# Optimization experiments

Hardware: AMD Instinct MI355X
Metric: run time of the kernel (lower is better)

The kernel has to match this reference:

```python
"""One layer of a chunk-causal hybrid streaming-encoder trunk.

Per layer (sandwich RMSNorm + adaLN shift/scale/gate from conditioning c on every sub-layer):
  x += 1/2 * gate1 * postnorm(SwiGLU_1(mod(prenorm(x))))           macaron half-step FFN
  x +=       gate2 * postnorm(W_out [norm(gMLP-SGU group) ; norm(FoX group)])
  x += 1/2 * gate3 * postnorm(SwiGLU_2(mod(prenorm(x))))           macaron half-step FFN
The token-mixing sub-layer uses ONE combined input projection whose columns are partitioned
between the two head groups (spatial-gating channel groups, forgetting-attention heads), and
ONE output projection over their concatenated outputs.

Inputs:  x (BATCH, SEQ, D_MODEL) float32, c (BATCH, D_MODEL) float32, per-layer parameters
         stacked along a leading DEPTH axis.
Output:  (BATCH, SEQ, D_MODEL).
"""
import jax, jax.numpy as jnp
from jax import lax

D_MODEL = 1024
BATCH = 8
SEQ = 4096
DEPTH = 1

CHUNK = 64
D_MIX = D_MODEL
D_A = D_MIX // 2
D_B = D_MIX - D_A
H_A = 8
DH_A = D_A // H_A
H_B = 8
DH_B = D_B // H_B
SGU_BLOCK = 128
Q_BLOCK = 128
D_FF = 2816
N_SUB = 3
OFF_Z_A = 0
OFF_Q = 2 * D_A
OFF_K = OFF_Q + D_B
OFF_V = OFF_K + D_B
OFF_F = OFF_V + D_B
N_IN = OFF_F + H_B
EPS = 1e-6
NEG_INF = -1e30


def rms_norm(x, g):
    xf = x.astype(jnp.float32)
    y = xf * lax.rsqrt(jnp.mean(xf * xf, axis=-1, keepdims=True) + EPS)
    return (y * g.astype(jnp.float32)).astype(x.dtype)


def layer_norm(x, g, b):
    xf = x.astype(jnp.float32)
    mu = jnp.mean(xf, axis=-1, keepdims=True)
    xc = xf - mu
    y = xc * lax.rsqrt(jnp.mean(xc * xc, axis=-1, keepdims=True) + EPS)
    return (y * g.astype(jnp.float32) + b.astype(jnp.float32)).astype(x.dtype)


def modulate(x, g_pre, shift, scale):
    return rms_norm(x, g_pre) * (1 + scale[:, None, :]) + shift[:, None, :]


def swiglu(h, w_gate, w_up, w_down):
    return (jax.nn.silu(h @ w_gate) * (h @ w_up)) @ w_down


def spatial_gating(z, ln_g, ln_b, w_s, b_s):
    """gMLP spatial gating unit, chunk-causal. z (B,S,2*D_A) -> (B,S,D_A)."""
    b_, s_, _ = z.shape
    z = jax.nn.gelu(z)
    u, v = z[..., :D_A], z[..., D_A:]
    v = layer_norm(v, ln_g, ln_b)
    v = v.reshape(b_, s_ // SGU_BLOCK, SGU_BLOCK, H_A, DH_A)
    pos = jnp.arange(SGU_BLOCK)
    mask = (pos[None, :] // CHUNK) <= (pos[:, None] // CHUNK)
    w = jnp.where(mask[None], w_s, jnp.zeros((), w_s.dtype))
    gate = jnp.einsum('hij,bnjhc->bnihc', w, v) + b_s.T[None, None, :, :, None]
    return u * gate.reshape(b_, s_, D_A)


def forgetting_attention(q, k, v, log_f):
    """FoX attention. q,k,v (B,H,S,Dh); log_f (B,H,S) float32. Per-frame causal."""
    s_ = q.shape[2]
    cum = jnp.cumsum(log_f, axis=-1)
    scale = DH_B ** -0.5
    outs = []
    for blk in range(s_ // Q_BLOCK):
        q0 = blk * Q_BLOCK
        q1 = q0 + Q_BLOCK
        logits = jnp.einsum('bhqd,bhkd->bhqk', q[:, :, q0:q1], k[:, :, :q1]).astype(jnp.float32) * scale
        logits = logits + cum[:, :, q0:q1, None] - cum[:, :, None, :q1]
        qpos = q0 + jnp.arange(Q_BLOCK)
        kpos = jnp.arange(q1)
        logits = jnp.where(kpos[None, :] <= qpos[:, None], logits, NEG_INF)
        p = jax.nn.softmax(logits, axis=-1).astype(v.dtype)
        outs.append(jnp.einsum('bhqk,bhkd->bhqd', p, v[:, :, :q1]))
    return jnp.concatenate(outs, axis=2)


def hybrid_mixer(h, w_in, sgu_ln_g, sgu_ln_b, sgu_w, sgu_b, fox_b_f, gnorm_a_g, gnorm_b_g, w_out):
    """Parallel head groups: h (B,S,D) -> (B,S,D)."""
    b_, s_, _ = h.shape
    proj = h @ w_in
    y_a = spatial_gating(proj[..., OFF_Z_A:OFF_Q], sgu_ln_g, sgu_ln_b, sgu_w, sgu_b)

    def heads(t):
        return t.reshape(b_, s_, H_B, DH_B).transpose(0, 2, 1, 3)

    q = heads(proj[..., OFF_Q:OFF_K])
    k = heads(proj[..., OFF_K:OFF_V])
    v = heads(proj[..., OFF_V:OFF_F])
    log_f = jax.nn.log_sigmoid(proj[..., OFF_F:N_IN].astype(jnp.float32)
                               + fox_b_f.astype(jnp.float32)).transpose(0, 2, 1)
    y_b = forgetting_attention(q, k, v, log_f).transpose(0, 2, 1, 3).reshape(b_, s_, D_B)
    y = jnp.concatenate([rms_norm(y_a, gnorm_a_g), rms_norm(y_b, gnorm_b_g)], axis=-1)
    return y @ w_out


def setup_inputs(seed: int = 0) -> dict:
    key = jax.random.key(seed)
    ks = jax.random.split(key, 20)
    f32 = jnp.float32
    n = lambda k, shape, s: jax.random.normal(k, shape, f32) * s
    return {
        'x': n(ks[0], (BATCH, SEQ, D_MODEL), 1.0),
        'c': n(ks[1], (BATCH, D_MODEL), 1.0),
        'w_ada': n(ks[2], (DEPTH, D_MODEL, N_SUB * 3 * D_MODEL), 0.1 * D_MODEL ** -0.5),
        'b_ada': n(ks[3], (DEPTH, N_SUB * 3 * D_MODEL), 0.01),
        'norm_pre_g': 1.0 + n(ks[4], (DEPTH, N_SUB, D_MODEL), 0.02),
        'norm_post_g': 1.0 + n(ks[5], (DEPTH, N_SUB, D_MODEL), 0.02),
        'ffn_w_gate': n(ks[6], (DEPTH, 2, D_MODEL, D_FF), D_MODEL ** -0.5),
        'ffn_w_up': n(ks[7], (DEPTH, 2, D_MODEL, D_FF), D_MODEL ** -0.5),
        'ffn_w_down': n(ks[8], (DEPTH, 2, D_FF, D_MODEL), D_FF ** -0.5),
        'w_in': n(ks[9], (DEPTH, D_MODEL, N_IN), D_MODEL ** -0.5),
        'sgu_ln_g': 1.0 + n(ks[10], (DEPTH, D_A), 0.02),
        'sgu_ln_b': n(ks[11], (DEPTH, D_A), 0.02),
        'sgu_w': n(ks[12], (DEPTH, H_A, SGU_BLOCK, SGU_BLOCK), SGU_BLOCK ** -0.5),
        'sgu_b': 1.0 + n(ks[13], (DEPTH, H_A, SGU_BLOCK), 0.02),
        'fox_b_f': 2.0 + n(ks[14], (DEPTH, H_B), 0.5),
        'gnorm_a_g': 1.0 + n(ks[15], (DEPTH, D_A), 0.02),
        'gnorm_b_g': 1.0 + n(ks[16], (DEPTH, D_B), 0.02),
        'w_out': n(ks[17], (DEPTH, D_MIX, D_MODEL), D_MIX ** -0.5),
    }


def reference(x, c, w_ada, b_ada, norm_pre_g, norm_post_g, ffn_w_gate, ffn_w_up, ffn_w_down,
              w_in, sgu_ln_g, sgu_ln_b, sgu_w, sgu_b, fox_b_f, gnorm_a_g, gnorm_b_g, w_out):
    b_ = x.shape[0]
    for l in range(DEPTH):
        mod = (jax.nn.silu(c) @ w_ada[l] + b_ada[l]).reshape(b_, N_SUB, 3, D_MODEL)
        shift, scale, gate = mod[:, :, 0], mod[:, :, 1], mod[:, :, 2]

        h = modulate(x, norm_pre_g[l, 0], shift[:, 0], scale[:, 0])
        h = swiglu(h, ffn_w_gate[l, 0], ffn_w_up[l, 0], ffn_w_down[l, 0])
        x = x + 0.5 * (1 + gate[:, 0, None, :]) * rms_norm(h, norm_post_g[l, 0])

        h = modulate(x, norm_pre_g[l, 1], shift[:, 1], scale[:, 1])
        h = hybrid_mixer(h, w_in[l], sgu_ln_g[l], sgu_ln_b[l], sgu_w[l], sgu_b[l], fox_b_f[l],
                         gnorm_a_g[l], gnorm_b_g[l], w_out[l])
        x = x + (1 + gate[:, 1, None, :]) * rms_norm(h, norm_post_g[l, 1])

        h = modulate(x, norm_pre_g[l, 2], shift[:, 2], scale[:, 2])
        h = swiglu(h, ffn_w_gate[l, 1], ffn_w_up[l, 1], ffn_w_down[l, 1])
        x = x + 0.5 * (1 + gate[:, 2, None, :]) * rms_norm(h, norm_post_g[l, 2])
    return x
```

## Files before the change

kernel.hip:

```cpp
#include <hip/hip_runtime.h>
#include <hip/hip_cooperative_groups.h>
#include <hip/hip_bf16.h>
#include <cstdio>
#include <cstdint>
#include <cmath>
namespace cg = cooperative_groups;
__device__ __forceinline__ int otid() { int t = threadIdx.x; asm volatile("" : "+v"(t)); return t; }
namespace pg8 {
#define PG8_LAS __attribute__((address_space(3)))
typedef unsigned short bf16_t;
typedef short bf16x8 __attribute__((ext_vector_type(8)));
typedef float f32x4 __attribute__((ext_vector_type(4)));
typedef unsigned u32x4 __attribute__((ext_vector_type(4)));
constexpr int BM = 256, BK = 64, HALF = 128, HTB = HALF * BK * 2  , STAGE_BYTES = 8 * HTB, NXCD = 8, WGM = 8;

__host__ __device__ __forceinline__ int lds_byte(int r, int c) { const int st = (r >> 4) * 2 + (c >> 5), rr = r & 15, cc = c & 31, ob = rr * 64 + cc * 2; return st * 1024 + (ob ^ (((ob >> 9) & 1) << 5)); }
__host__ __device__ __forceinline__ void stage_rc(int b, int& R, int& C) { const int st = b / 1024, sb = b % 1024, swz = sb ^ (((sb >> 9) & 1) << 5); R = (st >> 1) * 16 + swz / 64; C = (st & 1) * 32 + (swz % 64) / 2; }
__host__ __device__ __forceinline__ int perm32(int rho) { const int n = rho >> 4, i = rho & 15; return 8 * (i >> 2) + 4 * n + (i & 3); }

struct Unit { int pm, pn; };
struct Gemm { const bf16_t* A; const bf16_t* Bt; int M, N, K; };

struct StaticOrder {
    int nM, nN, nwg, G, c;
    __host__ __device__ void init(int M, int N, int G_, int c_) { nM = M / BM; nN = N / BM; nwg = nM * nN; G = G_; c = c_; }
    __host__ __device__ bool next(int i, Unit& u) const {
        const long L = (long)i * G + c; if (L >= nwg) return false;
        int wgid = (int)L; { const int q = nwg / NXCD, r = nwg % NXCD, xcd = wgid % NXCD, off = wgid / NXCD; wgid = (xcd < r ? xcd * (q + 1) : r * (q + 1) + (xcd - r) * q) + off; }
        const int nig = WGM * nN, gid = wgid / nig, fm = gid * WGM, gsz = (nM - fm) < WGM ? (nM - fm) : WGM;
        u.pm = fm + ((wgid % nig) % gsz); u.pn = (wgid % nig) / gsz; return true;
    }
    __device__ __forceinline__ void a_ready(const Unit&) const {}
    __device__ __forceinline__ void done(const Unit&) const {}
};

__device__ __forceinline__ unsigned cvt_pk_bf16(float lo, float hi) { unsigned r; asm volatile("v_cvt_pk_bf16_f32 %0, %1, %2" : "=v"(r) : "v"(lo), "v"(hi)); return r; }
typedef float f32x2 __attribute__((ext_vector_type(2)));
__device__ __forceinline__ float fast_sigmoid(float t) { return __builtin_amdgcn_rcpf(1.0f + __builtin_amdgcn_exp2f(-1.4426950408889634f * t)); }
struct EpiSwiGLU {
    static constexpr bool PERM = true, AFTER_DRAIN = false;
    bf16_t* O; int ldc;
    __device__ __forceinline__ void operator()(const f32x4 (&acc)[2][2][4][2], const Unit& u, int wr, int wc, int fr, int fq) const {
        const int row0 = u.pm * BM + wr * 64 + fr; const int col0 = u.pn * HALF + wc * 32 + 8 * fq;
#pragma unroll
        for (int ai = 0; ai < 2; ++ai)
#pragma unroll
            for (int m = 0; m < 4; ++m) { bf16_t* rowp = O + (size_t)(row0 + ai * HALF + m * 16) * ldc + col0;
                float o[8];
#pragma unroll
                for (int n = 0; n < 2; ++n)
#pragma unroll
                    for (int e = 0; e < 4; ++e) { const float g = acc[ai][0][m][n][e], up = acc[ai][1][m][n][e]; o[n * 4 + e] = g * fast_sigmoid(g) * up; }
                u32x4 w; w.x = cvt_pk_bf16(o[0], o[1]); w.y = cvt_pk_bf16(o[2], o[3]); w.z = cvt_pk_bf16(o[4], o[5]); w.w = cvt_pk_bf16(o[6], o[7]);
                *(u32x4*)rowp = w; }
    }
};
struct EpiBf16Ss {
    static constexpr bool PERM = true, AFTER_DRAIN = false;
    bf16_t* O; int ldc; float* ss; int M;
    __device__ __forceinline__ void operator()(const f32x4 (&acc)[2][2][4][2], const Unit& u, int wr, int wc, int fr, int fq) const {
        const int row0 = u.pm * BM + wr * 64 + fr; const int col0 = u.pn * BM + wc * 32 + 8 * fq;
        float* ssp = ss + (size_t)(u.pn * 4 + wc) * M;
#pragma unroll
        for (int ai = 0; ai < 2; ++ai)
#pragma unroll
            for (int m = 0; m < 4; ++m) { const int row = row0 + ai * HALF + m * 16; bf16_t* rowp = O + (size_t)row * ldc + col0; float q = 0.f;
#pragma unroll
                for (int bj = 0; bj < 2; ++bj) { const f32x4 v0 = acc[ai][bj][m][0], v1 = acc[ai][bj][m][1];
                    q += (v0[0] * v0[0] + v0[1] * v0[1]) + (v0[2] * v0[2] + v0[3] * v0[3]) + (v1[0] * v1[0] + v1[1] * v1[1]) + (v1[2] * v1[2] + v1[3] * v1[3]);
                    u32x4 w; w.x = cvt_pk_bf16(v0[0], v0[1]); w.y = cvt_pk_bf16(v0[2], v0[3]); w.z = cvt_pk_bf16(v1[0], v1[1]); w.w = cvt_pk_bf16(v1[2], v1[3]);
                    *(u32x4*)(rowp + bj * HALF) = w; }
                q += __shfl_xor(q, 16); q += __shfl_xor(q, 32);
                if (fq == 0) ssp[row] = q; }
    }
};
struct EpiMixIn {
    static constexpr bool PERM = true, AFTER_DRAIN = false;
    bf16_t* ZG; bf16_t* Q; size_t qkv_stride; float qscale;
    __device__ __forceinline__ void operator()(const f32x4 (&acc)[2][2][4][2], const Unit& u, int wr, int wc, int fr, int fq) const {
        const int row0 = u.pm * BM + wr * 64 + fr;
        bf16_t* base; int ldc, colt; float sc = 1.f; const bool gelu = u.pn < 4;
        if (u.pn < 4) { base = ZG; ldc = 1024; colt = u.pn * BM; }
        else { const int t = (u.pn - 4) >> 1; base = Q + (size_t)t * qkv_stride; ldc = 512; colt = ((u.pn - 4) & 1) * BM; if (t == 0) sc = qscale; }
        const int col0 = colt + wc * 32 + 8 * fq;
#pragma unroll
        for (int ai = 0; ai < 2; ++ai)
#pragma unroll
            for (int m = 0; m < 4; ++m) { bf16_t* rowp = base + (size_t)(row0 + ai * HALF + m * 16) * ldc + col0;
#pragma unroll
                for (int bj = 0; bj < 2; ++bj) { float o[8];
#pragma unroll
                    for (int n = 0; n < 2; ++n)
#pragma unroll
                        for (int e = 0; e < 4; ++e) { float x = acc[ai][bj][m][n][e];
                            if (gelu) { const float t = 1.5957691216057308f * (x + 0.044715f * x * x * x); x = x * fast_sigmoid(t); } else x *= sc;
                            o[n * 4 + e] = x; }
                    u32x4 w; w.x = cvt_pk_bf16(o[0], o[1]); w.y = cvt_pk_bf16(o[2], o[3]); w.z = cvt_pk_bf16(o[4], o[5]); w.w = cvt_pk_bf16(o[6], o[7]);
                    *(u32x4*)(rowp + bj * HALF) = w; } }
    }
};

template <class Epi, class Sched, bool ALIGN_EPI = false, bool SP2 = false>
__device__ __forceinline__ void gemm_phase(PG8_LAS unsigned char* lds, const Gemm g, const Sched& S, const Epi& E) {
    const int tid = otid(), wid = __builtin_amdgcn_readfirstlane(tid >> 6), lane = tid & 63, wr = wid >> 2, wc = wid & 3, fr = lane & 15, fq = lane >> 4;
    const int K = g.K, nt = K / BK;
    unsigned voffA[2], voffB[2];
#pragma unroll
    for (int i = 0; i < 2; ++i) { int R, C; stage_rc(tid * 16 + i * 8192, R, C); const int Rb = Epi::PERM ? ((R & ~31) + perm32(R & 31)) : R;
        voffA[i] = (unsigned)(R * K + C) * 2u; voffB[i] = (unsigned)(Rb * K + C) * 2u; }
    const size_t kstep = (size_t)(BK * 2);
    const size_t hstep = (size_t)HALF * K * 2;
    const size_t tstep = 2 * hstep;
    const unsigned ldsw = (unsigned)wid * 1024u;
    const int aoff = lds_byte(wr * 64 + fr, fq * 8), boff = lds_byte(wc * 32 + fr, fq * 8);
#define PG8_SA(b, h) (((b) * 2 + (h)) * HTB)
#define PG8_SB(b, h) ((4 + (b) * 2 + (h)) * HTB)
#define PG8_STAGE(bufoff, gbase, voff) do { _Pragma("unroll") for (int _i = 0; _i < 2; ++_i) \
        __builtin_amdgcn_global_load_lds((const unsigned*)((const char*)(gbase) + (voff)[_i]), (PG8_LAS unsigned*)(lds + (bufoff) + ldsw + _i * 8192), 16, 0, 0); } while (0)
#define PG8_LDA(dst, b, h) do { _Pragma("unroll") for (int m = 0; m < 4; ++m) _Pragma("unroll") for (int k = 0; k < 2; ++k) dst[m][k] = *(const PG8_LAS bf16x8*)(lds + PG8_SA(b, h) + aoff + m * 2048 + k * 1024); } while (0)
#define PG8_LDB(dst, b, h) do { _Pragma("unroll") for (int n = 0; n < 2; ++n) _Pragma("unroll") for (int k = 0; k < 2; ++k) dst[n][k] = *(const PG8_LAS bf16x8*)(lds + PG8_SB(b, h) + boff + n * 2048 + k * 1024); } while (0)
#define PG8_MMA(ai, bj, At, Bt) do { __builtin_amdgcn_s_setprio(1); _Pragma("unroll") for (int m = 0; m < 4; ++m) _Pragma("unroll") for (int n = 0; n < 2; ++n) _Pragma("unroll") for (int k = 0; k < 2; ++k) \
        acc[ai][bj][m][n] = __builtin_amdgcn_mfma_f32_16x16x32_bf16(Bt[n][k], At[m][k], acc[ai][bj][m][n], 0, 0, 0); __builtin_amdgcn_s_setprio(0); } while (0)
#define PG8_WAIT_V(n) asm volatile("s_waitcnt vmcnt(" #n ")" ::: "memory")
#define PG8_WAIT_L(n) asm volatile("s_waitcnt lgkmcnt(" #n ")" ::: "memory")
#define PG8_BAR __builtin_amdgcn_s_barrier()
#define PG8_SCHED __builtin_amdgcn_sched_barrier(0)
    Unit cur, nxt; int ui = 0;
    if (!S.next(0, cur)) return;
    f32x4 acc[2][2][4][2];
#pragma unroll
    for (int a = 0; a < 2; ++a)
#pragma unroll
        for (int b = 0; b < 2; ++b)
#pragma unroll
            for (int m = 0; m < 4; ++m)
#pragma unroll
                for (int n = 0; n < 2; ++n) acc[a][b][m][n] = (f32x4){0.f, 0.f, 0.f, 0.f};
    bf16x8 At[4][2], B0[2][2], B1[2][2];
    const char* cA = (const char*)g.A + (size_t)cur.pm * tstep; const char* cB = (const char*)g.Bt + (size_t)cur.pn * tstep;
    S.a_ready(cur);
    if constexpr (SP2) {
        PG8_STAGE(PG8_SB(0, 0), cB, voffB); PG8_STAGE(PG8_SB(0, 1), cB + hstep, voffB); PG8_STAGE(PG8_SA(0, 0), cA, voffA); PG8_STAGE(PG8_SA(0, 1), cA + hstep, voffA);
        if (wr == 1) PG8_BAR;
        PG8_WAIT_V(2); PG8_BAR;
        PG8_STAGE(PG8_SB(1, 0), cB + kstep, voffB); PG8_STAGE(PG8_SA(1, 0), cA + kstep, voffA); PG8_STAGE(PG8_SB(1, 1), cB + hstep + kstep, voffB);
        PG8_WAIT_V(6); PG8_BAR;
    } else {
        PG8_STAGE(PG8_SB(0, 0), cB, voffB); PG8_STAGE(PG8_SA(0, 0), cA, voffA); PG8_STAGE(PG8_SB(0, 1), cB + hstep, voffB); PG8_STAGE(PG8_SA(0, 1), cA + hstep, voffA);
        if (wr == 1) PG8_BAR;
        PG8_WAIT_V(4); PG8_BAR;
        PG8_STAGE(PG8_SB(1, 0), cB + kstep, voffB); PG8_STAGE(PG8_SA(1, 0), cA + kstep, voffA); PG8_STAGE(PG8_SB(1, 1), cB + hstep + kstep, voffB);
        PG8_WAIT_V(6); PG8_BAR;
    }
    for (;;) {
        const bool has_next = S.next(ui + 1, nxt);
        const char* nA = has_next ? (const char*)g.A + (size_t)nxt.pm * tstep : cA; const char* nB = has_next ? (const char*)g.Bt + (size_t)nxt.pn * tstep : cB;
        for (int t = 0; t < nt; t += 2) {
            const bool last = (t == nt - 2);
            const char* a1 = cA + (size_t)(t + 1) * kstep;
            const char* a2 = last ? nA : cA + (size_t)(t + 2) * kstep; const char* b2 = last ? nB : cB + (size_t)(t + 2) * kstep;
            const char* a3 = a2 + kstep; const char* b3 = b2 + kstep;
            if (last && has_next) S.a_ready(nxt);
            if constexpr (SP2) {
            PG8_LDB(B0, 0, 0); PG8_LDB(B1, 0, 1); PG8_SCHED; PG8_LDA(At, 0, 0); PG8_STAGE(PG8_SA(1, 1), a1 + hstep, voffA);
            PG8_WAIT_V(8); PG8_WAIT_L(0); PG8_BAR; PG8_MMA(0, 0, At, B0); PG8_MMA(0, 1, At, B1); PG8_BAR; PG8_SCHED;
            PG8_LDA(At, 0, 1); PG8_STAGE(PG8_SB(0, 0), b2, voffB); PG8_STAGE(PG8_SB(0, 1), b2 + hstep, voffB); PG8_STAGE(PG8_SA(0, 0), a2, voffA);
            PG8_WAIT_V(8); PG8_WAIT_L(0); PG8_BAR; PG8_MMA(1, 0, At, B0); PG8_MMA(1, 1, At, B1); PG8_BAR; PG8_SCHED;
            PG8_LDB(B0, 1, 0); PG8_LDB(B1, 1, 1); PG8_SCHED; PG8_LDA(At, 1, 0); PG8_STAGE(PG8_SA(0, 1), a2 + hstep, voffA);
            PG8_WAIT_V(8); PG8_WAIT_L(0); PG8_BAR; PG8_MMA(0, 0, At, B0); PG8_MMA(0, 1, At, B1); PG8_BAR; PG8_SCHED;
            PG8_LDA(At, 1, 1); PG8_STAGE(PG8_SB(1, 0), b3, voffB); PG8_STAGE(PG8_SB(1, 1), b3 + hstep, voffB); PG8_STAGE(PG8_SA(1, 0), a3, voffA);
            PG8_WAIT_V(8); PG8_WAIT_L(0); PG8_BAR; PG8_MMA(1, 0, At, B0); PG8_MMA(1, 1, At, B1); PG8_BAR; PG8_SCHED;
            } else {
            PG8_LDB(B0, 0, 0); PG8_SCHED; PG8_LDA(At, 0, 0); PG8_STAGE(PG8_SA(1, 1), a1 + hstep, voffA);
            PG8_WAIT_L(8); PG8_BAR; PG8_WAIT_L(0); PG8_MMA(0, 0, At, B0); PG8_BAR; PG8_SCHED;
            PG8_LDB(B1, 0, 1); PG8_STAGE(PG8_SB(0, 0), b2, voffB);
            PG8_BAR; PG8_WAIT_L(0); PG8_MMA(0, 1, At, B1); PG8_BAR;
            PG8_LDA(At, 0, 1); PG8_STAGE(PG8_SA(0, 0), a2, voffA);
            PG8_BAR; PG8_WAIT_L(0); PG8_MMA(1, 0, At, B0); PG8_BAR; PG8_SCHED;
            PG8_STAGE(PG8_SB(0, 1), b2 + hstep, voffB);
            PG8_WAIT_V(6); PG8_BAR; PG8_MMA(1, 1, At, B1); PG8_BAR;
            PG8_LDB(B0, 1, 0); PG8_SCHED; PG8_LDA(At, 1, 0); PG8_STAGE(PG8_SA(0, 1), a2 + hstep, voffA);
            PG8_WAIT_L(8); PG8_BAR; PG8_WAIT_L(0); PG8_MMA(0, 0, At, B0); PG8_BAR; PG8_SCHED;
            PG8_LDB(B1, 1, 1); PG8_STAGE(PG8_SB(1, 0), b3, voffB);
            PG8_BAR; PG8_WAIT_L(0); PG8_MMA(0, 1, At, B1); PG8_BAR;
            PG8_LDA(At, 1, 1); PG8_STAGE(PG8_SA(1, 0), a3, voffA);
            PG8_BAR; PG8_WAIT_L(0); PG8_MMA(1, 0, At, B0); PG8_BAR; PG8_SCHED;
            PG8_STAGE(PG8_SB(1, 1), b3 + hstep, voffB);
            PG8_WAIT_V(6); PG8_BAR; PG8_MMA(1, 1, At, B1); PG8_BAR;
            }
        }
        if constexpr (ALIGN_EPI) { if (wr == 0) PG8_BAR; }
        if constexpr (!Epi::AFTER_DRAIN) { E(acc, cur, wr, wc, fr, fq); S.done(cur); }
        if (!has_next) break;
#pragma unroll
        for (int a = 0; a < 2; ++a)
#pragma unroll
            for (int b = 0; b < 2; ++b)
#pragma unroll
                for (int m = 0; m < 4; ++m)
#pragma unroll
                    for (int n = 0; n < 2; ++n) acc[a][b][m][n] = (f32x4){0.f, 0.f, 0.f, 0.f};
        cur = nxt; cA = nA; cB = nB; ++ui;
        if constexpr (ALIGN_EPI) { if (wr == 1) PG8_BAR; }
    }
    PG8_WAIT_V(0);
    if constexpr (!ALIGN_EPI) { if (wr == 0) PG8_BAR; }
    PG8_BAR;
    if constexpr (Epi::AFTER_DRAIN) { E.fused(acc, cur, wr, wc, fr, fq, lds, wid, lane); S.done(cur); }
#undef PG8_SA
#undef PG8_SB
#undef PG8_STAGE
#undef PG8_LDA
#undef PG8_LDB
#undef PG8_MMA
#undef PG8_WAIT_V
#undef PG8_WAIT_L
#undef PG8_BAR
#undef PG8_SCHED
}
}

#ifndef PG8_SP2
#define PG8_SP2 true
#endif
#ifndef PG8_ALIGN
#define PG8_ALIGN true
#endif
#include <hip/hip_bf16.h>
#include <cmath>
namespace attn_body {
using bf16=__hip_bfloat16;
using bf16x8=__attribute__((ext_vector_type(8)))short;
using s16x4=__attribute__((ext_vector_type(4)))short;
using f32x16=__attribute__((ext_vector_type(16)))float;
using u32x4=__attribute__((ext_vector_type(4)))unsigned;
using u32x2=__attribute__((ext_vector_type(2)))unsigned;
constexpr int BATCH=8,NHEAD=8,SEQ=4096,D=64,DM=NHEAD*D,OPITCH=1024;
constexpr int NW=8,QBLK=32,QB=QBLK*NW,KVBLK=64,NQB=SEQ/QB;
constexpr int ATTN_PITCH=DM, ATTN_UNIT_ROWS=QB;
__device__ __forceinline__ int crow(int r,int hi){return (r&3)+8*(r>>2)+4*hi;}
#define SBAR() __builtin_amdgcn_sched_barrier(0)
__device__ __forceinline__ void cmask(f32x16&p0,f32x16&p1,int jb,int qrel,int hi){
  const float NEG=-INFINITY; int kb=64*jb+4*hi;
  #pragma unroll
  for(int r=0;r<16;++r){int kv=kb+(r&3)+8*(r>>2); if(kv>qrel)p0[r]=NEG; if(kv+32>qrel)p1[r]=NEG;}
}

constexpr int NSLOT=3, SLOTB=8192;
constexpr int LDS_K=0, LDS_V=NSLOT*SLOTB, LDS_WS=2*NSLOT*SLOTB, LDS_OST=LDS_WS+NW*64*4, LDS_BIAS=LDS_OST+NW*4096, LDS_BYTES=LDS_BIAS+SEQ*8;
constexpr float C2=0.125f*1.4426950408889634f;
__device__ __forceinline__ void glds16(const void*gsrc,unsigned lds_dst){unsigned keep;
  asm volatile("s_mov_b32 %0, m0\n\ts_mov_b32 m0, %2\n\ts_nop 0\n\tglobal_load_lds_dwordx4 %1, off\n\ts_mov_b32 m0, %0":"=&s"(keep):"v"(gsrc),"s"(lds_dst):"memory");}
__device__ __forceinline__ float max3f(float a,float b,float c){float r;asm("v_max3_f32 %0, %1, %2, %3":"=v"(r):"v"(a),"v"(b),"v"(c));return r;}
__device__ __forceinline__ float max2f(float a,float b){float r;asm("v_max_f32_e32 %0, %1, %2":"=v"(r):"v"(a),"v"(b));return r;}
__device__ __forceinline__ float fadd_s(float a,float b){float r;asm("v_add_f32_e32 %0, %1, %2":"=v"(r):"v"(a),"v"(b));return r;}
__device__ __forceinline__ float fsub_s(float a,float b){float r;asm("v_sub_f32_e32 %0, %1, %2":"=v"(r):"v"(a),"v"(b));return r;}
typedef float f32x2_t __attribute__((ext_vector_type(2))); typedef __bf16 bf16x2_t __attribute__((ext_vector_type(2)));
__device__ __forceinline__ unsigned cvtpk_s(float lo,float hi){f32x2_t v={lo,hi};bf16x2_t b=__builtin_convertvector(v,bf16x2_t);return __builtin_bit_cast(unsigned,b);}
#define WAIT_BAR(N) asm volatile("s_waitcnt vmcnt(" #N ") lgkmcnt(0)\n\ts_barrier":::"memory")

__device__ __forceinline__ void qkt(f32x16&p0,f32x16&p1,const char*Kslot,const bf16x8*qr,const f32x16&negm,int r32,int hi,bf16x8 kx0,bf16x8 kx1,bf16x8 qx){
  const char*kb=Kslot+hi*1024+r32*16;
  p0=__builtin_amdgcn_mfma_f32_32x32x16_bf16(kx0,qx,negm,0,0,0);p1=__builtin_amdgcn_mfma_f32_32x32x16_bf16(kx1,qx,negm,0,0,0);
  #pragma unroll
  for(int d0=0;d0<4;++d0){
    const bf16x8 b0=*reinterpret_cast<const bf16x8*>(kb+d0*2048);
    const bf16x8 b1=*reinterpret_cast<const bf16x8*>(kb+d0*2048+512);
    p0=__builtin_amdgcn_mfma_f32_32x32x16_bf16(b0,qr[d0],p0,0,0,0);p1=__builtin_amdgcn_mfma_f32_32x32x16_bf16(b1,qr[d0],p1,0,0,0);}
}
typedef __attribute__((address_space(3))) const char* lds_cptr;
typedef short v4i16_t __attribute__((ext_vector_type(4)));
__device__ __forceinline__ void kload8(bf16x8*kf,lds_cptr kp){
  kf[0]=*(const __attribute__((address_space(3))) bf16x8*)(kp);      kf[1]=*(const __attribute__((address_space(3))) bf16x8*)(kp+512);
  kf[2]=*(const __attribute__((address_space(3))) bf16x8*)(kp+2048); kf[3]=*(const __attribute__((address_space(3))) bf16x8*)(kp+2560);
  kf[4]=*(const __attribute__((address_space(3))) bf16x8*)(kp+4096); kf[5]=*(const __attribute__((address_space(3))) bf16x8*)(kp+4608);
  kf[6]=*(const __attribute__((address_space(3))) bf16x8*)(kp+6144); kf[7]=*(const __attribute__((address_space(3))) bf16x8*)(kp+6656);
}
__device__ __forceinline__ void kload2(bf16x8*kf,lds_cptr kp,int j){ kf[2*j]=*(const __attribute__((address_space(3))) bf16x8*)(kp+j*2048); kf[2*j+1]=*(const __attribute__((address_space(3))) bf16x8*)(kp+j*2048+512); }
__device__ __forceinline__ s16x4 vtr(lds_cptr p){ return __builtin_bit_cast(s16x4,__builtin_amdgcn_ds_read_tr16_b64_v4i16((__attribute__((address_space(3))) v4i16_t*)p)); }
__device__ __forceinline__ float rowmax(const f32x16&p0,const f32x16&p1){
  float a=max3f(p0[0],p0[1],p1[0]),b=max3f(p0[2],p0[3],p1[1]);a=max3f(a,p1[2],p1[3]);
  #pragma unroll
  for(int r=4;r<16;r+=4){a=max3f(a,p0[r],p0[r+1]);b=max3f(b,p0[r+2],p0[r+3]);a=max3f(a,p1[r],p1[r+1]);b=max3f(b,p1[r+2],p1[r+3]);}
  const float m=max2f(a,b);
  auto rr=__builtin_amdgcn_permlane32_swap(__float_as_uint(m),__float_as_uint(m),false,false);
  return max2f(__uint_as_float(rr[0]),__uint_as_float(rr[1]));
}
__device__ __forceinline__ void pv(f32x16*o,int vb,bf16x8 pa0,bf16x8 pa1,bf16x8 pa2,bf16x8 pa3){
  #pragma unroll
  for(int d0=0;d0<2;++d0){s16x4 lo[4],hi[4];
    #pragma unroll
    for(int ks=0;ks<4;++ks){
      asm volatile("ds_read_b64_tr_b16 %0,%1 offset:%c2":"=&v"(lo[ks]):"v"(vb),"i"(d0*4096+ks*1024):"memory");
      asm volatile("ds_read_b64_tr_b16 %0,%1 offset:%c2":"=&v"(hi[ks]):"v"(vb),"i"(d0*4096+ks*1024+512):"memory");}
    asm volatile("s_waitcnt lgkmcnt(0)":::"memory");SBAR();
    #define PK(k) (bf16x8){lo[k][0],lo[k][1],lo[k][2],lo[k][3],hi[k][0],hi[k][1],hi[k][2],hi[k][3]}
    o[d0]=__builtin_amdgcn_mfma_f32_32x32x16_bf16(pa0,PK(0),o[d0],0,0,0);
    o[d0]=__builtin_amdgcn_mfma_f32_32x32x16_bf16(pa1,PK(1),o[d0],0,0,0);
    o[d0]=__builtin_amdgcn_mfma_f32_32x32x16_bf16(pa2,PK(2),o[d0],0,0,0);
    o[d0]=__builtin_amdgcn_mfma_f32_32x32x16_bf16(pa3,PK(3),o[d0],0,0,0);
    #undef PK
  }
}

#ifndef ATTN_STORE16
#define ATTN_STORE16(p,v) (*(u32x4*)(p)=(v))
#endif
template<int THRL> __device__ __forceinline__ void attn_unit(int b,int h,int qb,const bf16*Q,const bf16*__restrict__ K,const bf16*__restrict__ V,bf16*O,const float*__restrict__ cum2,float*ssb,char*shm){
  const int tid=otid(),lane=tid&63,r32=lane&31,hi=lane>>5; const int wid=__builtin_amdgcn_readfirstlane(tid>>6);
  const long rowbase=(long)b*SEQ; const int q0=qb*QB;
  const bf16*Qw=Q+(rowbase+q0+wid*QBLK)*DM+h*D;
  const bf16*Kh=K+rowbase*DM+h*D,*Vh=V+rowbase*DM+h*D;
  const lds_cptr shm3=(lds_cptr)shm;
  const unsigned lds0=(unsigned)(uintptr_t)shm;
  float*wsf=(float*)(shm+LDS_WS)+wid*64;
  const bf16*ksrc=Kh+(long)lane*DM+wid*8;
  const bf16*vsrc=Vh+(long)(16*(wid&3)+(lane>>2))*DM+(wid>>2)*32+(lane&3)*8;
  const unsigned kdst=lds0+LDS_K+wid*1024, vdst=lds0+LDS_V+wid*1024;
  #define DMA_K(t,slot) glds16(ksrc+(long)(t)*KVBLK*DM,(unsigned)__builtin_amdgcn_readfirstlane(kdst+(slot)))
  #define DMA_V(t,slot) glds16(vsrc+(long)(t)*KVBLK*DM,(unsigned)__builtin_amdgcn_readfirstlane(vdst+(slot)))
  const int vb0=(int)(lds0+LDS_V)+((lane>>4)&1)*32+(lane&3)*8+(4*hi+((lane&15)>>2))*64;
  const char*Kbase=shm+LDS_K; bf16x8 kf[8];
  const lds_cptr kp0=shm3+LDS_K+hi*1024+r32*16; const lds_cptr vp0=shm3+LDS_V+((lane>>4)&1)*32+(lane&3)*8+(4*hi+((lane&15)>>2))*64;
  const int NT=(q0+QB)/KVBLK;
  { const float*cumh=cum2+(long)(b*NHEAD+h)*SEQ; const float cref=cumh[q0];
    for(int i=tid;i<q0+QB;i+=NW*64){ const float x=cref-cumh[i]; const unsigned u1=__float_as_uint(x)&0xffff0000u; const float r1=x-__uint_as_float(u1);
      const unsigned u2=__float_as_uint(r1)&0xffff0000u; const float r2=r1-__uint_as_float(u2); const unsigned u3=__float_as_uint(r2)&0xffff0000u;
      u32x2 w; w.x=(u1>>16)|u2; w.y=u3>>16; *(__attribute__((address_space(3))) u32x2*)(shm3+LDS_BIAS+i*8)=w; } }
  const lds_cptr bp0=shm3+LDS_BIAS+r32*8;
  bf16x8 qx; { const u32x4 t=(hi==0)?(u32x4){0x3F803F80u,0x00003F80u,0u,0u}:(u32x4){0u,0u,0u,0u}; qx=__builtin_bit_cast(bf16x8,t); }
  #define BIASLD(t,which) ({ const u32x2 w_=*(const __attribute__((address_space(3))) u32x2*)(bp0+(t)*512+(which)*256); const u32x4 t_=(u32x4){w_.x,w_.y,0u,0u}; __builtin_bit_cast(bf16x8,t_); })
  DMA_K(0,0);DMA_V(0,0);DMA_K(1,SLOTB);
  bf16x8 qr[4];
  #pragma unroll
  for(int d0=0;d0<4;++d0)qr[d0]=*reinterpret_cast<const bf16x8*>(&Qw[(long)r32*DM+d0*16+hi*8]);
  float mhat=0.f,l_reg=0.f;f32x16 o[2];o[0]=f32x16{};o[1]=f32x16{};f32x16 negm=f32x16{};asm volatile("":"+v"(negm));
  const int qrel=wid*QBLK+r32;
  #define CMASK(P0,P1,t) do{int jb_=(t)-(NT-4); if(jb_>=0)cmask(P0,P1,jb_,qrel,hi);}while(0)
  bool resc=false;
  #define START(P0,P1) do{ const float rm=rowmax(P0,P1); resc=false; \
    { const float dl=rm; mhat=fadd_s(mhat,dl); \
      _Pragma("unroll") for(int r=0;r<16;++r){P0[r]=fsub_s(P0[r],dl);P1[r]=fsub_s(P1[r],dl);} \
      _Pragma("unroll") for(int r=0;r<16;++r)negm[r]=-mhat; asm volatile("":"+v"(negm)); } \
    _Pragma("unroll") for(int r=0;r<16;++r)P0[r]=__builtin_amdgcn_exp2f(P0[r]); }while(0)
  #define RESC() do{ if(resc){ asm volatile("s_waitcnt lgkmcnt(0)":::"memory"); \
      _Pragma("unroll") for(int d_=0;d_<2;++d_) _Pragma("unroll") for(int r=0;r<16;++r)o[d_][r]*=wsf[crow(r,hi)]; } }while(0)
  f32x16 pA0,pA1,pB0,pB1;
  int sl_prev=0,sl_cur=0,sl_next=SLOTB;
  #define ROT() do{sl_prev=sl_cur;sl_cur=sl_next;sl_next=(sl_next==(NSLOT-1)*SLOTB)?0:sl_next+SLOTB;}while(0)
  DMA_K(2,2*SLOTB);
  WAIT_BAR(3);
  qkt(pA0,pA1,Kbase,qr,negm,r32,hi,BIASLD(0,0),BIASLD(0,1),qx);asm volatile("s_nop 15\n\ts_nop 7":"+v"(pA0),"+v"(pA1));CMASK(pA0,pA1,0);
  START(pA0,pA1);
  _Pragma("unroll") for(int r=0;r<16;++r)pA1[r]=__builtin_amdgcn_exp2f(pA1[r]);
  WAIT_BAR(0);
  DMA_K(3,0);DMA_V(1,SLOTB);
  ROT();
  kload8(kf,kp0+sl_cur);
  WAIT_BAR(2);
  s16x4 vlo[8],vhi[8]; u32x4 pw0,pw1,pw2,pw3;
  #define PKW(P,B) cvtpk_s(P[B],P[B+1])
  #define PAF(k) __builtin_bit_cast(bf16x8,pw##k)
  #define VFR(i) (bf16x8){vlo[i][0],vlo[i][1],vlo[i][2],vlo[i][3],vhi[i][0],vhi[i][1],vhi[i][2],vhi[i][3]}
  #define PIN(x) asm volatile("":"+v"(x))
  #define MX3(a,b,c) __builtin_fmaxf(__builtin_fmaxf((a),(b)),(c))
  #define GAPA(MF,A0,A1,A2,A3,W0,W1,PW) do{ MF; sacc+=A0; sacc+=A1; sacc+=A2; sacc+=A3; PIN(sacc); W0; W1; PIN(PW); SBAR(); }while(0)
  #define EX(v) __builtin_amdgcn_exp2f(v)
  #define GAPB(MF,X,B) do{ MF; X[B]=EX(X[B]); X[B+1]=EX(X[B+1]); X[B+2]=EX(X[B+2]); X[B+3]=EX(X[B+3]); PIN(X); SBAR(); }while(0)
  #define VRD(i) do{ vlo[i]=vtr(vp_+(((i)>>2)*4096+((i)&3)*1024)); vhi[i]=vtr(vp_+(((i)>>2)*4096+((i)&3)*1024+512)); }while(0)
  #define KRD(G,j) do{ if(G){ kload2(kf,kp0+sl_next,j); SBAR(); } }while(0)
  #define STEP(C0,C1,P0,P1,t,GK,GV,GL) do{ SBAR(); \
    const lds_cptr vp_=vp0+sl_prev; \
    C0=__builtin_amdgcn_mfma_f32_32x32x16_bf16(kbx0,qx,negm,0,0,0); C1=__builtin_amdgcn_mfma_f32_32x32x16_bf16(kbx1,qx,negm,0,0,0); SBAR(); \
    VRD(0); SBAR(); float sacc=(P0[0]+P0[1]); \
    GAPA(C0=__builtin_amdgcn_mfma_f32_32x32x16_bf16(kf[0],qr[0],C0,0,0,0), P0[2],P0[3],P0[4],P0[5],     pw0[0]=PKW(P0,0), pw0[1]=PKW(P0,2), pw0); \
    VRD(4); SBAR(); GAPA(C1=__builtin_amdgcn_mfma_f32_32x32x16_bf16(kf[1],qr[0],C1,0,0,0), P0[6],P0[7],P0[8],P0[9],     pw0[2]=PKW(P0,4), pw0[3]=PKW(P0,6), pw0); \
    VRD(1); SBAR(); GAPA(C0=__builtin_amdgcn_mfma_f32_32x32x16_bf16(kf[2],qr[1],C0,0,0,0),   P0[10],P0[11],P0[12],P0[13], pw1[0]=PKW(P0,8), pw1[1]=PKW(P0,10), pw1); \
    VRD(5); SBAR(); GAPA(C1=__builtin_amdgcn_mfma_f32_32x32x16_bf16(kf[3],qr[1],C1,0,0,0),   P0[14],P0[15],P1[0],P1[1],   pw1[2]=PKW(P0,12),pw1[3]=PKW(P0,14), pw1); \
    VRD(2); SBAR(); GAPA(C0=__builtin_amdgcn_mfma_f32_32x32x16_bf16(kf[4],qr[2],C0,0,0,0),   P1[2],P1[3],P1[4],P1[5],     pw2[0]=PKW(P1,0), pw2[1]=PKW(P1,2), pw2); \
    VRD(6); SBAR(); GAPA(C1=__builtin_amdgcn_mfma_f32_32x32x16_bf16(kf[5],qr[2],C1,0,0,0),   P1[6],P1[7],P1[8],P1[9],     pw2[2]=PKW(P1,4), pw2[3]=PKW(P1,6), pw2); \
    VRD(3); SBAR(); GAPA(C0=__builtin_amdgcn_mfma_f32_32x32x16_bf16(kf[6],qr[3],C0,0,0,0),   P1[10],P1[11],P1[12],P1[13], pw3[0]=PKW(P1,8), pw3[1]=PKW(P1,10), pw3); \
    VRD(7); SBAR(); GAPA(C1=__builtin_amdgcn_mfma_f32_32x32x16_bf16(kf[7],qr[3],C1,0,0,0),   P1[14],P1[15],0.f,0.f,       pw3[2]=PKW(P1,12),pw3[3]=PKW(P1,14), pw3); \
    l_reg+=sacc; \
    if(GK){DMA_K((t)+3,sl_cur);} if(GV){DMA_V((t)+1,sl_next);} \
    CMASK(C0,C1,t); \
    { float a=MX3(C0[0],C0[1],C1[0]),b=MX3(C0[2],C0[3],C1[1]); a=MX3(a,C1[2],C1[3]); \
      _Pragma("unroll") for(int r=4;r<16;r+=4){a=MX3(a,C0[r],C0[r+1]);b=MX3(b,C0[r+2],C0[r+3]);a=MX3(a,C1[r],C1[r+1]);b=MX3(b,C1[r+2],C1[r+3]);} \
      float rm=__builtin_fmaxf(a,b); { auto rr=__builtin_amdgcn_permlane32_swap(__float_as_uint(rm),__float_as_uint(rm),false,false); rm=__builtin_fmaxf(__uint_as_float(rr[0]),__uint_as_float(rr[1])); } \
      resc=false; \
      if(__builtin_expect(__any(rm>(float)THRL),0)){ const float dl=__builtin_fmaxf(rm,0.f); mhat+=dl; \
        _Pragma("unroll") for(int r=0;r<16;++r){C0[r]-=dl;C1[r]-=dl;} \
        _Pragma("unroll") for(int r=0;r<16;++r)negm[r]=-mhat; asm volatile("":"+v"(negm)); \
        const float f=__builtin_amdgcn_exp2f(-dl); l_reg*=f; if(hi==0)wsf[r32]=f; resc=true; } } \
    SBAR(); \
    GAPB(o[0]=__builtin_amdgcn_mfma_f32_32x32x16_bf16(PAF(0),VFR(0),o[0],0,0,0), C0,0); \
    GAPB(o[1]=__builtin_amdgcn_mfma_f32_32x32x16_bf16(PAF(0),VFR(4),o[1],0,0,0), C0,4); \
    KRD(GL,0); GAPB(o[0]=__builtin_amdgcn_mfma_f32_32x32x16_bf16(PAF(1),VFR(1),o[0],0,0,0), C0,8); \
    KRD(GL,1); GAPB(o[1]=__builtin_amdgcn_mfma_f32_32x32x16_bf16(PAF(1),VFR(5),o[1],0,0,0), C0,12); \
    KRD(GL,2); GAPB(o[0]=__builtin_amdgcn_mfma_f32_32x32x16_bf16(PAF(2),VFR(2),o[0],0,0,0), C1,0); \
    KRD(GL,3); GAPB(o[1]=__builtin_amdgcn_mfma_f32_32x32x16_bf16(PAF(2),VFR(6),o[1],0,0,0), C1,4); \
    GAPB(o[0]=__builtin_amdgcn_mfma_f32_32x32x16_bf16(PAF(3),VFR(3),o[0],0,0,0), C1,8); \
    GAPB(o[1]=__builtin_amdgcn_mfma_f32_32x32x16_bf16(PAF(3),VFR(7),o[1],0,0,0), C1,12); \
    if(GL){ kbx0=BIASLD((t)+1,0); kbx1=BIASLD((t)+1,1); } \
    }while(0)
  int t=1; bf16x8 kbx0=BIASLD(1,0),kbx1=BIASLD(1,1);
  #undef CMASK
  #define CMASK(P0,P1,t) do{}while(0)
  for(;t+5<NT;t+=2){
    STEP(pB0,pB1,pA0,pA1,t,true,true,true);     WAIT_BAR(2); RESC(); ROT();
    STEP(pA0,pA1,pB0,pB1,t+1,true,true,true);   WAIT_BAR(2); RESC(); ROT();
  }
  #undef CMASK
  #define CMASK(P0,P1,t) do{int jb_=(t)-(NT-4); if(jb_>=0)cmask(P0,P1,jb_,qrel,hi);}while(0)
  #define ENDW(tt) do{ if((tt)+3<NT){WAIT_BAR(2);} else if((tt)+2<NT){WAIT_BAR(1);} else {WAIT_BAR(0);} }while(0)
  for(;t+1<NT;t+=2){
    STEP(pB0,pB1,pA0,pA1,t,(t+3<NT),(t+1<NT),(t+1<NT));       ENDW(t);   RESC(); ROT();
    STEP(pA0,pA1,pB0,pB1,t+1,(t+4<NT),(t+2<NT),(t+2<NT));     ENDW(t+1); RESC(); ROT();
  }
  STEP(pB0,pB1,pA0,pA1,NT-1,false,false,false); RESC();
  { float sacc=pB0[0]+pB0[1]; _Pragma("unroll") for(int r=2;r<16;++r)sacc+=pB0[r]; _Pragma("unroll") for(int r=0;r<16;++r)sacc+=pB1[r]; l_reg+=sacc;
    pw0=(u32x4){PKW(pB0,0),PKW(pB0,2),PKW(pB0,4),PKW(pB0,6)};pw1=(u32x4){PKW(pB0,8),PKW(pB0,10),PKW(pB0,12),PKW(pB0,14)};pw2=(u32x4){PKW(pB1,0),PKW(pB1,2),PKW(pB1,4),PKW(pB1,6)};pw3=(u32x4){PKW(pB1,8),PKW(pB1,10),PKW(pB1,12),PKW(pB1,14)};
    SBAR(); pv(o,vb0+sl_cur,PAF(0),PAF(1),PAF(2),PAF(3)); }
  #undef PKW
  #undef PAF
  #undef VFR
  #undef PIN
  #undef MX3
  #undef GAPA
  #undef GAPB
  #undef EX
  #undef VRD
  #undef KRD
  #undef STEP
  #undef ENDW
  {auto rr=__builtin_amdgcn_permlane32_swap(__float_as_uint(l_reg),__float_as_uint(l_reg),false,false);l_reg=__uint_as_float(rr[0])+__uint_as_float(rr[1]);}
  if(hi==0)wsf[32+r32]=l_reg;asm volatile("s_waitcnt lgkmcnt(0)":::"memory");
  float rli[16];
  #pragma unroll
  for(int r=0;r<16;++r)rli[r]=__builtin_amdgcn_rcpf(wsf[32+crow(r,hi)]);
  bf16*Ow=O+(rowbase+q0+wid*QBLK)*OPITCH+h*D; float*ssw=ssb+(long)h*(BATCH*SEQ)+rowbase+q0+wid*QBLK;
  { bf16*stg=(bf16*)(shm+LDS_OST)+wid*2048;
    #pragma unroll
    for(int r=0;r<16;++r){const int orow=crow(r,hi);
      #pragma unroll
      for(int d0=0;d0<2;++d0)stg[orow*64+d0*32+r32]=__float2bfloat16(o[d0][r]*rli[r]);}
    asm volatile("s_waitcnt lgkmcnt(0)":::"memory");
    #pragma unroll
    for(int i=0;i<4;++i){const int row=i*8+(lane>>3),ch=lane&7; const u32x4 v=*(const u32x4*)(stg+row*64+ch*8); ATTN_STORE16(Ow+(long)row*OPITCH+ch*8,v);
      float q=0.f;
      #pragma unroll
      for(int e=0;e<4;++e){const float lo=__uint_as_float(v[e]<<16),hi2=__uint_as_float(v[e]&0xffff0000u); q+=lo*lo+hi2*hi2;}
      q+=__shfl_xor(q,1);q+=__shfl_xor(q,2);q+=__shfl_xor(q,4); if(ch==0)ssw[row]=q;} }
  asm volatile("s_waitcnt lgkmcnt(0)\n\ts_barrier":::"memory");
  #undef DMA_K
  #undef DMA_V
  #undef BIASLD
  #undef CMASK
  #undef START
  #undef RESC
  #undef ROT
}
constexpr int ATTN_LDS_BYTES=LDS_BYTES;
struct AttnTensors { const bf16* Q; const bf16* K; const bf16* V; bf16* O; const float* cum2; float* ssb; };
struct AttnUnit { int bh; int qb; };
struct StaticOrder {
  int vcu;
  __device__ __forceinline__ explicit StaticOrder(int grid,int block):vcu((block%8)*(grid/8)+block/8){}
  __device__ __forceinline__ bool next(int i,AttnUnit&u)const{ if(i>=4||vcu>=256)return false; const int s=vcu&3; u.bh=vcu>>2; u.qb=(i==0)?s:(i==1)?7-s:(i==2)?8+s:15-s; return true; }
  __device__ __forceinline__ void a_ready(const AttnUnit&)const{}
  __device__ __forceinline__ void done(const AttnUnit&)const{}
};
template<class Sched,int THRL=8> __device__ __forceinline__ void attn_phase(char*lds,const AttnTensors&T,const Sched&S){
  AttnUnit u;
  for(int i=0;S.next(i,u);++i){ S.a_ready(u); attn_unit<THRL>(u.bh/NHEAD,u.bh%NHEAD,u.qb,T.Q,T.K,T.V,T.O,T.cum2,T.ssb,lds); S.done(u); }
}
#undef SBAR
#undef WAIT_BAR
}
constexpr int NWAVES = 8;
constexpr int BATCH = 8, SEQ = 4096, DM_ = 1024, DFF = 2816, NIN = 2568, DA = 512, HA = 8, HB = 8;
constexpr int M = BATCH * SEQ;
constexpr float EPS = 1e-6f;
constexpr size_t MiB = 1u << 20;
constexpr size_t WS_MOD = 0;
constexpr size_t WS_LOGF = 1 * MiB;
constexpr size_t WS_CUM = 2 * MiB;
constexpr size_t WS_SS = 3 * MiB;
constexpr size_t WS_SSA = 5 * MiB;
constexpr size_t WS_SSB = 6 * MiB;
constexpr size_t WS_WGU0 = 8 * MiB;
constexpr size_t WS_WGU1 = 20 * MiB;
constexpr size_t WS_WD0 = 32 * MiB;
constexpr size_t WS_WD1 = 38 * MiB;
constexpr size_t WS_WIN = 44 * MiB;
constexpr size_t WS_WOUT = 50 * MiB;
constexpr size_t WS_H = 64 * MiB;
constexpr size_t WS_HD = 128 * MiB;
constexpr size_t WS_ACT = 192 * MiB;
constexpr size_t WS_ZG = 192 * MiB;
constexpr size_t WS_Q = 256 * MiB, WS_K = 288 * MiB, WS_V = 320 * MiB;
constexpr size_t WS_Y = 352 * MiB;
constexpr size_t WS_END = 416 * MiB;
static_assert(WS_ACT + (size_t)M * DFF * 2 <= WS_END && WS_Y + (size_t)M * 1024 * 2 <= WS_END, "ws map");
constexpr int LDS_BYTES = 147456;
constexpr int LDS_BARST = LDS_BYTES - 64;
constexpr size_t WS_CTL = 7 * MiB, CTL_BYTES = 16384;

#define GAS __attribute__((address_space(1)))
#define LAS __attribute__((address_space(3)))
typedef unsigned short bf16;
typedef unsigned v4u __attribute__((ext_vector_type(4)));
typedef unsigned v2u __attribute__((ext_vector_type(2)));
typedef float f32x4 __attribute__((ext_vector_type(4)));
typedef short bf16x8 __attribute__((ext_vector_type(8)));
#define LDS_WAIT() asm volatile("s_waitcnt lgkmcnt(0)" ::: "memory")
__device__ __forceinline__ unsigned f2bf(float f) { unsigned u = __builtin_bit_cast(unsigned, f); return (u + 0x7fffu + ((u >> 16) & 1u)) >> 16; }
__device__ __forceinline__ unsigned pk2(float lo, float hi) { return f2bf(lo) | (f2bf(hi) << 16); }
__device__ __forceinline__ float bf_lo(unsigned w) { return __builtin_bit_cast(float, w << 16); }
__device__ __forceinline__ float bf_hi(unsigned w) { return __builtin_bit_cast(float, w & 0xffff0000u); }
__device__ __forceinline__ float wave_sum(float v) {
#pragma unroll
    for (int o = 1; o < 64; o <<= 1) v += __shfl_xor(v, o);
    return v;
}

#define XB_TMO      128
#define XB_XCNT(j)  (256  + 64 * (j))
#define XB_XSUB(j)  (1280 + 64 * (j))
#define XB_XGEN(j)  (2304 + 64 * (j))
#define XB_TOP      3328
#define XB_TOPGEN   3392
#define XCD_BAR_WORDS 3456
#define XB_SPIN_CAP (1u << 18)

__device__ __forceinline__ unsigned xb_ld(unsigned* p)              { return __hip_atomic_load(p, __ATOMIC_RELAXED, __HIP_MEMORY_SCOPE_AGENT); }
__device__ __forceinline__ unsigned xb_add(unsigned* p, unsigned v) { return __hip_atomic_fetch_add(p, v, __ATOMIC_RELAXED, __HIP_MEMORY_SCOPE_AGENT); }
__device__ __forceinline__ unsigned xb_xcc_id() { return (unsigned)__builtin_amdgcn_s_getreg((3 << 11) | 20) & 0xFu; }
#define XB_SPIN(cond, bar) do { unsigned _sp = 0; while (cond) { __builtin_amdgcn_s_sleep(1); \
    if ((++_sp & 255u) == 0u) { if (xb_ld(&(bar)[XB_TMO])) break; if (_sp > XB_SPIN_CAP) { atomicAdd(&(bar)[XB_TMO], 1u); break; } } } } while (0)

struct XcdBarrier {
    unsigned* bar; unsigned x;
    volatile LAS unsigned* st;
};

__device__ __forceinline__ XcdBarrier xcd_barrier_post(unsigned* bar, volatile LAS unsigned* st) {
    XcdBarrier b; b.bar = bar; b.x = xb_xcc_id(); b.st = st;
    if (threadIdx.x == 0) (void)xb_add(&bar[XB_XCNT(b.x)], 1u);
    return b;
}
__device__ __forceinline__ void xcd_barrier_complete(unsigned* bar, unsigned x, unsigned& nloc, unsigned& nx) {
    const unsigned G = gridDim.x * gridDim.y * gridDim.z;
    unsigned sum, cnt, mine, sp = 0u;
    for (;;) {
        sum = 0u; cnt = 0u; mine = 0u;
#pragma unroll
        for (unsigned j = 0; j < 16; ++j) { const unsigned c = xb_ld(&bar[XB_XCNT(j)]); sum += c; cnt += (c > 0u) ? 1u : 0u; mine = (j == x) ? c : mine; }
        if (sum == G) break;
        __builtin_amdgcn_s_sleep(1);
        if ((++sp & 255u) == 0u) { if (xb_ld(&bar[XB_TMO])) break; if (sp > XB_SPIN_CAP) { atomicAdd(&bar[XB_TMO], 1u); break; } }
    }
    nloc = mine > 0u ? mine : 1u; nx = cnt > 0u ? cnt : 1u;
}

__device__ __forceinline__ void xcd_barrier(const XcdBarrier& b) {
    asm volatile("s_waitcnt vmcnt(0)" ::: "memory");
    __syncthreads();
    if (threadIdx.x == 0) {
        unsigned* bar = b.bar;
        __builtin_amdgcn_s_waitcnt(0);
        unsigned nloc = b.st[0], nx = b.st[1];
        if (nloc == 0u) { xcd_barrier_complete(bar, b.x, nloc, nx); b.st[0] = nloc; b.st[1] = nx; }
        const unsigned old = xb_add(&bar[XB_XSUB(b.x)], 1u);
        const unsigned gen = old / nloc;
        if (old + 1u == (gen + 1u) * nloc) {
            __builtin_amdgcn_fence(__ATOMIC_RELEASE, "agent");
            asm volatile("s_waitcnt vmcnt(0)" ::: "memory");
            const unsigned og = xb_add(&bar[XB_TOP], 1u);
            const unsigned tg = og / nx;
            if (og + 1u == (tg + 1u) * nx) xb_add(&bar[XB_TOPGEN], 1u);
            else XB_SPIN(xb_ld(&bar[XB_TOPGEN]) == tg, bar);
            __builtin_amdgcn_fence(__ATOMIC_ACQUIRE, "agent");
            xb_add(&bar[XB_XGEN(b.x)], 1u);
            asm volatile("s_waitcnt vmcnt(0)" ::: "memory");
        } else {
            XB_SPIN(xb_ld(&bar[XB_XGEN(b.x)]) == gen, bar);
            __builtin_amdgcn_fence(__ATOMIC_ACQUIRE, "agent");
            asm volatile("s_waitcnt vmcnt(0)" ::: "memory");
        }
    }
    __syncthreads();
}

struct Params {
    const float *x, *c, *w_ada, *b_ada, *pre_g, *post_g, *w_gate, *w_up, *w_down, *w_in, *ln_g, *ln_b, *sgu_w, *sgu_b, *b_f, *gn_a, *gn_b, *w_out;
    float* out; unsigned char* ws;
};

__device__ __forceinline__ void adaln_item(const Params& p, LAS unsigned char* lds, int cgp, int tid, int lane, int wave) {
    LAS float* sc = (LAS float*)lds;
    LAS float* red = (LAS float*)(lds + 32768);
    for (int idx = tid; idx < 8192; idx += 512) { const int b = idx >> 10, k = idx & 1023; const float v = p.c[idx]; sc[k * 8 + b] = v * pg8::fast_sigmoid(v); }
    __syncthreads();
    float acc[8];
#pragma unroll
    for (int b = 0; b < 8; ++b) acc[b] = 0.f;
    const float* wp = p.w_ada + (size_t)(wave * 128) * 9216 + cgp * 64 + lane;
#pragma unroll 8
    for (int k = 0; k < 128; ++k) { const float wv = wp[(size_t)k * 9216]; const f32x4 s0 = *(const LAS f32x4*)(sc + (wave * 128 + k) * 8), s1 = *(const LAS f32x4*)(sc + (wave * 128 + k) * 8 + 4);
        acc[0] += s0[0] * wv; acc[1] += s0[1] * wv; acc[2] += s0[2] * wv; acc[3] += s0[3] * wv; acc[4] += s1[0] * wv; acc[5] += s1[1] * wv; acc[6] += s1[2] * wv; acc[7] += s1[3] * wv; }
#pragma unroll
    for (int b = 0; b < 8; ++b) red[(wave * 8 + b) * 64 + lane] = acc[b];
    __syncthreads();
    { const int b = wave; float s = 0.f;
#pragma unroll
      for (int w = 0; w < 8; ++w) s += red[(w * 8 + b) * 64 + lane];
      const int j = cgp * 64 + lane; ((float*)(p.ws + WS_MOD))[b * 9216 + j] = s + p.b_ada[j]; }
    __syncthreads();
}
__device__ __forceinline__ void transpose_item(const float* W, int ldw, int k0, int n0, bf16* WT, int K, int drow0, LAS float* scr, int lane) {
#pragma unroll 8
    for (int i = 0; i < 32; ++i) { const int kk = 2 * i + (lane >> 5); scr[kk * 33 + (lane & 31)] = W[(size_t)(k0 + kk) * ldw + n0 + (lane & 31)]; }
    LDS_WAIT(); asm volatile("" ::: "memory");
    const int c = lane & 7;
#pragma unroll
    for (int j = 0; j < 4; ++j) { const int n = (lane >> 3) + 8 * j; const LAS float* s = scr + (8 * c) * 33 + n;
        v4u o; o.x = pk2(s[0 * 33], s[1 * 33]); o.y = pk2(s[2 * 33], s[3 * 33]); o.z = pk2(s[4 * 33], s[5 * 33]); o.w = pk2(s[6 * 33], s[7 * 33]);
        *(GAS v4u*)(WT + (size_t)(drow0 + n) * K + k0 + 8 * c) = o; }
    LDS_WAIT(); asm volatile("" ::: "memory");
}
__device__ __forceinline__ void convert_weights(const Params& p, LAS unsigned char* lds, int gw, int NGW, int lane, int wave) {
    LAS float* scr = (LAS float*)(lds + wave * 16384);
    constexpr int I_GU = 16 * 88, I_D = 44 * 32, I_IN = 16 * 80, I_OUT = 16 * 32;
    constexpr int NITEMS = 6 * I_GU + I_IN + I_OUT;
    static_assert(I_GU == I_D, "items");
    for (int it = gw; it < NITEMS; it += NGW) {
        int r = it;
        if (r < 4 * I_GU) {
            const int which = r / I_GU; r -= which * I_GU; const int f = which >> 1, up = which & 1;
            const int kb = r / 88, nb = r % 88, n0 = nb * 32;
            const float* W = (up ? p.w_up : p.w_gate) + (size_t)f * 1024 * DFF;
            bf16* WT = (bf16*)(p.ws + (f ? WS_WGU1 : WS_WGU0));
            transpose_item(W, DFF, kb * 64, n0, WT, 1024, 256 * (n0 >> 7) + (n0 & 127) + (up ? 128 : 0), scr, lane); continue; }
        r -= 4 * I_GU;
        if (r < 2 * I_D) { const int f = r / I_D; r -= f * I_D; const int kb = r / 32, nb = r % 32;
            transpose_item(p.w_down + (size_t)f * DFF * 1024, 1024, kb * 64, nb * 32, (bf16*)(p.ws + (f ? WS_WD1 : WS_WD0)), DFF, nb * 32, scr, lane); continue; }
        r -= 2 * I_D;
        if (r < I_IN) { const int kb = r / 80, nb = r % 80; transpose_item(p.w_in, NIN, kb * 64, nb * 32, (bf16*)(p.ws + WS_WIN), 1024, nb * 32, scr, lane); continue; }
        r -= I_IN;
        { const int kb = r / 32, nb = r % 32; transpose_item(p.w_out, 1024, kb * 64, nb * 32, (bf16*)(p.ws + WS_WOUT), 1024, nb * 32, scr, lane); }
    }
}

template <int MODE> __device__ __forceinline__ void ew_phase(const Params& p, LAS unsigned char* lds, int gw, int lane, const float* xin, int sub_res, float coef, int sub_next) {
    const int row0 = gw * 16; if (row0 >= M) return;
    const int b = row0 / SEQ;
    const float* mod = (const float*)(p.ws + WS_MOD) + (size_t)b * 9216;
    f32x4 G[4], A[4], S[4];
    if (MODE & 1) {
#pragma unroll
        for (int j = 0; j < 4; ++j) { const int col = 4 * lane + 256 * j; const f32x4 gt = *(const f32x4*)(mod + sub_res * 3072 + 2048 + col), pg = *(const f32x4*)(p.post_g + sub_res * 1024 + col); G[j] = coef * (1.0f + gt) * pg; }
        asm volatile("" : "+v"(G[0]), "+v"(G[1]), "+v"(G[2]), "+v"(G[3]) :: "memory");
    }
    if (MODE & 2) {
#pragma unroll
        for (int j = 0; j < 4; ++j) { const int col = 4 * lane + 256 * j; const f32x4 sh = *(const f32x4*)(mod + sub_next * 3072 + col), scl = *(const f32x4*)(mod + sub_next * 3072 + 1024 + col), pg = *(const f32x4*)(p.pre_g + sub_next * 1024 + col);
            A[j] = pg * (1.0f + scl); S[j] = sh; }
        asm volatile("" : "+v"(A[0]), "+v"(A[1]), "+v"(A[2]), "+v"(A[3]), "+v"(S[0]), "+v"(S[1]), "+v"(S[2]), "+v"(S[3]) :: "memory");
    }
    const LAS f32x4* wfl = (const LAS f32x4*)lds + lane;
    const float* ss = (const float*)(p.ws + WS_SS);
    const bf16* HD = (const bf16*)(p.ws + WS_HD);
    bf16* H = (bf16*)(p.ws + WS_H);
#pragma unroll 1
    for (int rr = 0; rr < 16; ++rr) {
        const int row = row0 + rr;
        f32x4 v[4];
#pragma unroll
        for (int j = 0; j < 4; ++j) v[j] = *(const f32x4*)(xin + (size_t)row * 1024 + 4 * lane + 256 * j);
        if (MODE & 1) {
            float q = 0.f;
#pragma unroll
            for (int t = 0; t < 16; ++t) q += ss[(size_t)t * M + row];
            const float rstd = 1.0f / sqrtf(q * (1.0f / 1024.0f) + EPS);
#pragma unroll
            for (int j = 0; j < 4; ++j) { const v2u hw = *(const v2u*)(HD + (size_t)row * 1024 + 4 * lane + 256 * j);
                const f32x4 hv = (f32x4){bf_lo(hw.x), bf_hi(hw.x), bf_lo(hw.y), bf_hi(hw.y)};
                v[j] = v[j] + G[j] * hv * rstd;
                *(f32x4*)(p.out + (size_t)row * 1024 + 4 * lane + 256 * j) = v[j]; }
        }
        if (MODE & 2) {
            float s2 = 0.f;
#pragma unroll
            for (int j = 0; j < 4; ++j) s2 += (v[j][0] * v[j][0] + v[j][1] * v[j][1]) + (v[j][2] * v[j][2] + v[j][3] * v[j][3]);
            const float r2 = 1.0f / sqrtf(wave_sum(s2) * (1.0f / 1024.0f) + EPS);
            f32x4 hq[4];
#pragma unroll
            for (int j = 0; j < 4; ++j) { hq[j] = v[j] * r2 * A[j] + S[j];
                v2u w; w.x = pk2(hq[j][0], hq[j][1]); w.y = pk2(hq[j][2], hq[j][3]);
                *(v2u*)(H + (size_t)row * 1024 + 4 * lane + 256 * j) = w; }
            if (MODE & 4) {
                f32x4 d0 = (f32x4){0.f, 0.f, 0.f, 0.f}, d1 = d0;
#pragma unroll
                for (int j = 0; j < 4; ++j)
#pragma unroll
                    for (int e = 0; e < 4; ++e) { d0 += hq[j][e] * wfl[((j * 4 + e) * 2 + 0) * 64]; d1 += hq[j][e] * wfl[((j * 4 + e) * 2 + 1) * 64]; }
                float dd[8] = {d0[0], d0[1], d0[2], d0[3], d1[0], d1[1], d1[2], d1[3]};
                float mine = 0.f;
#pragma unroll
                for (int hh = 0; hh < 8; ++hh) { const float t = wave_sum(dd[hh]); if (lane == hh) mine = t; }
                if (lane < 8) { const float z = mine + p.b_f[lane];
                    const float ls = (z < 0.f ? z : 0.f) - log1pf(expf(-fabsf(z)));
                    ((float*)(p.ws + WS_LOGF))[((size_t)(b * 8 + lane)) * SEQ + (row - b * SEQ)] = ls; }
            }
        }
    }
}
__device__ __forceinline__ void ew_fill_wf(const Params& p, LAS unsigned char* lds, int tid) {
    for (int idx = tid; idx < 2048; idx += NWAVES * 64) { const int l = idx & 63, half = (idx >> 6) & 1, e = (idx >> 7) & 3, j = idx >> 9;
        ((LAS f32x4*)lds)[idx] = *(const f32x4*)(p.w_in + (size_t)(4 * l + 256 * j + e) * NIN + 2560 + 4 * half); }
    __syncthreads();
}
__device__ __forceinline__ void scan_seq(const Params& p, int seq, int lane) {
    const float* src = (const float*)(p.ws + WS_LOGF) + (size_t)seq * SEQ + lane * 64;
    float* dst = (float*)(p.ws + WS_CUM) + (size_t)seq * SEQ + lane * 64;
    f32x4 v[16]; float run = 0.f;
#pragma unroll
    for (int i = 0; i < 16; ++i) { v[i] = *(const f32x4*)(src + 4 * i);
        run += v[i][0]; v[i][0] = run; run += v[i][1]; v[i][1] = run; run += v[i][2]; v[i][2] = run; run += v[i][3]; v[i][3] = run; }
    float incl = run;
#pragma unroll
    for (int o = 1; o < 64; o <<= 1) { const float t = __shfl_up(incl, o); if (lane >= o) incl += t; }
    const float excl = incl - run;
#pragma unroll
    for (int i = 0; i < 16; ++i) *(f32x4*)(dst + 4 * i) = (v[i] + excl) * 1.4426950408889634f;
}
constexpr int SGU_PITCH = 1044;
__device__ __forceinline__ void sgu_unit(const Params& p, LAS unsigned char* lds, int unit, int lane, int wave) {
    const int R0 = unit * 128;
    const bf16* ZG = (const bf16*)(p.ws + WS_ZG);
    bf16* Y = (bf16*)(p.ws + WS_Y);
    float* ssa = (float*)(p.ws + WS_SSA);
    {
        const f32x4 g0 = *(const f32x4*)(p.ln_g + 8 * lane), g1 = *(const f32x4*)(p.ln_g + 8 * lane + 4), b0 = *(const f32x4*)(p.ln_b + 8 * lane), b1 = *(const f32x4*)(p.ln_b + 8 * lane + 4);
        for (int rr = 0; rr < 16; ++rr) { const int r = wave * 16 + rr;
            const v4u w = *(const v4u*)(ZG + (size_t)(R0 + r) * 1024 + 512 + 8 * lane);
            f32x4 a = (f32x4){bf_lo(w.x), bf_hi(w.x), bf_lo(w.y), bf_hi(w.y)}, c = (f32x4){bf_lo(w.z), bf_hi(w.z), bf_lo(w.w), bf_hi(w.w)};
            const float mean = wave_sum((a[0] + a[1]) + (a[2] + a[3]) + (c[0] + c[1]) + (c[2] + c[3])) * (1.0f / 512.0f);
            a = a - mean; c = c - mean;
            const float var = wave_sum((a[0] * a[0] + a[1] * a[1]) + (a[2] * a[2] + a[3] * a[3]) + (c[0] * c[0] + c[1] * c[1]) + (c[2] * c[2] + c[3] * c[3])) * (1.0f / 512.0f);
            const float rstd = 1.0f / sqrtf(var + EPS);
            a = a * rstd * g0 + b0; c = c * rstd * g1 + b1;
            LAS unsigned* d = (LAS unsigned*)(lds + r * SGU_PITCH + 16 * lane);
            d[0] = pk2(a[0], a[1]); d[1] = pk2(a[2], a[3]); d[2] = pk2(c[0], c[1]); d[3] = pk2(c[2], c[3]); }
    }
    __syncthreads();
    const int fr = lane & 15, fq = lane >> 4;
    const int i = wave * 16 + fr;
    const int nks = wave < 4 ? 2 : 4;
    for (int h = 0; h < HA; ++h) {
        f32x4 acc[4];
#pragma unroll
        for (int nt = 0; nt < 4; ++nt) acc[nt] = (f32x4){0.f, 0.f, 0.f, 0.f};
        const float* Wr = p.sgu_w + (size_t)h * 16384 + (size_t)i * 128 + 8 * fq;
        for (int ks = 0; ks < nks; ++ks) {
            const f32x4 w0 = *(const f32x4*)(Wr + 32 * ks), w1 = *(const f32x4*)(Wr + 32 * ks + 4);
            v4u wu; wu.x = pk2(w0[0], w0[1]); wu.y = pk2(w0[2], w0[3]); wu.z = pk2(w1[0], w1[1]); wu.w = pk2(w1[2], w1[3]);
            const bf16x8 wfrag = __builtin_bit_cast(bf16x8, wu);
            const LAS unsigned short* vb = (const LAS unsigned short*)(lds + (32 * ks + 8 * fq) * SGU_PITCH + (64 * h + fr) * 2);
#pragma unroll
            for (int nt = 0; nt < 4; ++nt) { bf16x8 vf;
#pragma unroll
                for (int e = 0; e < 8; ++e) vf[e] = (short)vb[e * (SGU_PITCH / 2) + 16 * nt];
                acc[nt] = __builtin_amdgcn_mfma_f32_16x16x32_bf16(vf, wfrag, acc[nt], 0, 0, 0); }
        }
        const float bs = p.sgu_b[h * 128 + i];
        const size_t rowoff = (size_t)(R0 + i) * 1024; float q = 0.f;
#pragma unroll
        for (int nt = 0; nt < 4; ++nt) { const int c = 64 * h + 16 * nt + 4 * fq;
            const v2u uw = *(const v2u*)(ZG + rowoff + c);
            const f32x4 uv = (f32x4){bf_lo(uw.x), bf_hi(uw.x), bf_lo(uw.y), bf_hi(uw.y)};
            const f32x4 y = uv * (acc[nt] + bs);
            v2u o; o.x = pk2(y[0], y[1]); o.y = pk2(y[2], y[3]);
            const f32x4 yr = (f32x4){bf_lo(o.x), bf_hi(o.x), bf_lo(o.y), bf_hi(o.y)};
            q += (yr[0] * yr[0] + yr[1] * yr[1]) + (yr[2] * yr[2] + yr[3] * yr[3]);
            *(v2u*)(Y + rowoff + c) = o; }
        q += __shfl_xor(q, 16); q += __shfl_xor(q, 32);
        if (fq == 0) ssa[(size_t)h * M + R0 + i] = q;
    }
    __syncthreads();
}
__device__ __forceinline__ void ynorm_phase(const Params& p, int gw, int lane) {
    const int row0 = gw * 16; if (row0 >= M) return;
    const f32x4 ga0 = *(const f32x4*)(p.gn_a + 8 * lane), ga1 = *(const f32x4*)(p.gn_a + 8 * lane + 4), gb0 = *(const f32x4*)(p.gn_b + 8 * lane), gb1 = *(const f32x4*)(p.gn_b + 8 * lane + 4);
    const float* ssa = (const float*)(p.ws + WS_SSA); const float* ssb = (const float*)(p.ws + WS_SSB);
    bf16* Y = (bf16*)(p.ws + WS_Y);
    for (int rr = 0; rr < 16; ++rr) { const int row = row0 + rr;
        float qa = 0.f, qb = 0.f;
#pragma unroll
        for (int h = 0; h < 8; ++h) { qa += ssa[(size_t)h * M + row]; qb += ssb[(size_t)h * M + row]; }
        const float ra = 1.0f / sqrtf(qa * (1.0f / 512.0f) + EPS), rb = 1.0f / sqrtf(qb * (1.0f / 512.0f) + EPS);
        v4u* pa = (v4u*)(Y + (size_t)row * 1024 + 8 * lane); v4u* pb = (v4u*)(Y + (size_t)row * 1024 + 512 + 8 * lane);
        const v4u wa = *pa, wb = *pb; v4u oa, ob;
        oa.x = pk2(bf_lo(wa.x) * ra * ga0[0], bf_hi(wa.x) * ra * ga0[1]); oa.y = pk2(bf_lo(wa.y) * ra * ga0[2], bf_hi(wa.y) * ra * ga0[3]);
        oa.z = pk2(bf_lo(wa.z) * ra * ga1[0], bf_hi(wa.z) * ra * ga1[1]); oa.w = pk2(bf_lo(wa.w) * ra * ga1[2], bf_hi(wa.w) * ra * ga1[3]);
        ob.x = pk2(bf_lo(wb.x) * rb * gb0[0], bf_hi(wb.x) * rb * gb0[1]); ob.y = pk2(bf_lo(wb.y) * rb * gb0[2], bf_hi(wb.y) * rb * gb0[3]);
        ob.z = pk2(bf_lo(wb.z) * rb * gb1[0], bf_hi(wb.z) * rb * gb1[1]); ob.w = pk2(bf_lo(wb.w) * rb * gb1[2], bf_hi(wb.w) * rb * gb1[3]);
        *pa = oa; *pb = ob; }
}

#ifndef PROBE
#define PROBE 0
#endif
#define REPS(cond) for (int rep_ = 0; rep_ < ((cond) ? 2 : 1); ++rep_)
__global__ void __launch_bounds__(NWAVES * 64, 2) mega_fwd(Params p) {
    extern __shared__ __attribute__((aligned(16))) unsigned char lds_raw[];
    cg::grid_group grid = cg::this_grid();
    LAS unsigned char* lds = (LAS unsigned char*)lds_raw;
    if (threadIdx.x < 16) ((LAS unsigned*)(lds + LDS_BARST))[threadIdx.x] = 0u;
    __syncthreads();
    const XcdBarrier bar = xcd_barrier_post((unsigned*)(p.ws + WS_CTL), (volatile LAS unsigned*)(lds + LDS_BARST));
    if (p.ws == nullptr) grid.sync();
#define GRID_SYNC() xcd_barrier(bar)
    const int G = gridDim.x, bx = blockIdx.x, NGW = G * NWAVES;
#define LANEVARS const int tid = otid(), lane = tid & 63, wave = __builtin_amdgcn_readfirstlane(tid >> 6), gw = bx * NWAVES + wave; (void)tid; (void)lane; (void)wave; (void)gw
    bf16* H = (bf16*)(p.ws + WS_H); bf16* HD = (bf16*)(p.ws + WS_HD); bf16* ACT = (bf16*)(p.ws + WS_ACT);
    float* SS = (float*)(p.ws + WS_SS);

    REPS(PROBE == 3) { LANEVARS; for (int it = bx; it < 144; it += G) adaln_item(p, lds, it, tid, lane, wave);
      convert_weights(p, lds, gw, NGW, lane, wave); }
    if (PROBE == 1) for (int i = 0; i < 12; ++i) GRID_SYNC();
    GRID_SYNC();
    REPS(PROBE == 3) { LANEVARS; for (int g = gw; g * 16 < M; g += NGW) ew_phase<2>(p, lds, g, lane, p.x, 0, 0.f, 0); }
    GRID_SYNC();
    REPS(PROBE == 4) { pg8::Gemm g{H, (const bf16*)(p.ws + WS_WGU0), M, 2 * DFF, 1024}; pg8::StaticOrder S; S.init(M, 2 * DFF, G, bx);
      pg8::EpiSwiGLU E{ACT, DFF}; pg8::gemm_phase<pg8::EpiSwiGLU, pg8::StaticOrder, true, true>(lds, g, S, E); }
    GRID_SYNC();
    REPS(PROBE == 4) { pg8::Gemm g{ACT, (const bf16*)(p.ws + WS_WD0), M, 1024, DFF}; pg8::StaticOrder S; S.init(M, 1024, G, bx);
      pg8::EpiBf16Ss E{HD, 1024, SS, M}; pg8::gemm_phase<pg8::EpiBf16Ss, pg8::StaticOrder, true, true>(lds, g, S, E); }
    GRID_SYNC();
    REPS(PROBE == 3) { LANEVARS; ew_fill_wf(p, lds, tid); for (int g = gw; g * 16 < M; g += NGW) ew_phase<7>(p, lds, g, lane, p.x, 0, 0.5f, 1); }
    GRID_SYNC();
    { LANEVARS; if (wave == 0) for (int s = bx; s < BATCH * HB; s += G) scan_seq(p, s, lane); }
    REPS(PROBE == 4) { pg8::Gemm g{H, (const bf16*)(p.ws + WS_WIN), M, 2560, 1024}; pg8::StaticOrder S; S.init(M, 2560, G, bx);
      static_assert(WS_K - WS_Q == WS_V - WS_K, "qkv stride");
      pg8::EpiMixIn E{(bf16*)(p.ws + WS_ZG), (bf16*)(p.ws + WS_Q), (WS_K - WS_Q) / 2, attn_body::C2};
      pg8::gemm_phase<pg8::EpiMixIn, pg8::StaticOrder, true, true>(lds, g, S, E); }
    GRID_SYNC();
    REPS(PROBE == 2) {
    { LANEVARS; for (int u = bx; u < M / 128; u += G) sgu_unit(p, lds, u, lane, wave); }
    { const attn_body::AttnTensors AT{(const attn_body::bf16*)(p.ws + WS_Q), (const attn_body::bf16*)(p.ws + WS_K), (const attn_body::bf16*)(p.ws + WS_V),
                                      (attn_body::bf16*)(p.ws + WS_Y) + 512, (const float*)(p.ws + WS_CUM), (float*)(p.ws + WS_SSB)};
      const attn_body::StaticOrder S(G, bx);
      attn_body::attn_phase<attn_body::StaticOrder>((char*)lds_raw, AT, S); }
    }
    GRID_SYNC();
    { LANEVARS; for (int g = gw; g * 16 < M; g += NGW) ynorm_phase(p, g, lane); }
    GRID_SYNC();
    REPS(PROBE == 4) { pg8::Gemm g{(const bf16*)(p.ws + WS_Y), (const bf16*)(p.ws + WS_WOUT), M, 1024, 1024}; pg8::StaticOrder S; S.init(M, 1024, G, bx);
      pg8::EpiBf16Ss E{HD, 1024, SS, M}; pg8::gemm_phase<pg8::EpiBf16Ss, pg8::StaticOrder, true, true>(lds, g, S, E); }
    GRID_SYNC();
    { LANEVARS; for (int g = gw; g * 16 < M; g += NGW) ew_phase<3>(p, lds, g, lane, p.out, 1, 1.0f, 2); }
    GRID_SYNC();
    REPS(PROBE == 4) { pg8::Gemm g{H, (const bf16*)(p.ws + WS_WGU1), M, 2 * DFF, 1024}; pg8::StaticOrder S; S.init(M, 2 * DFF, G, bx);
      pg8::EpiSwiGLU E{ACT, DFF}; pg8::gemm_phase<pg8::EpiSwiGLU, pg8::StaticOrder, true, true>(lds, g, S, E); }
    GRID_SYNC();
    REPS(PROBE == 4) { pg8::Gemm g{ACT, (const bf16*)(p.ws + WS_WD1), M, 1024, DFF}; pg8::StaticOrder S; S.init(M, 1024, G, bx);
      pg8::EpiBf16Ss E{HD, 1024, SS, M}; pg8::gemm_phase<pg8::EpiBf16Ss, pg8::StaticOrder, true, true>(lds, g, S, E); }
    GRID_SYNC();
    { LANEVARS; for (int g = gw; g * 16 < M; g += NGW) ew_phase<1>(p, lds, g, lane, p.out, 2, 0.5f, 0); }
}

extern "C" void kernel_launch(void* const* d_in, const int* in_sizes, int n_in, void* d_out, int out_size, void* d_ws, size_t ws_size, hipStream_t stream) {
    static int grid = 0;
    if (grid == 0) {
        if (n_in != 18 || out_size != M * 1024 || ws_size < WS_END) { fprintf(stderr, "kernel_launch: unexpected problem shape (n_in %d out %d ws %zu)\n", n_in, out_size, ws_size); grid = -1; return; }
        int dev = 0, cus = 0, per_cu = 0;
        (void)hipGetDevice(&dev); (void)hipDeviceGetAttribute(&cus, hipDeviceAttributeMultiprocessorCount, dev);
        if (hipFuncSetAttribute((const void*)mega_fwd, hipFuncAttributeMaxDynamicSharedMemorySize, LDS_BYTES) != hipSuccess) { fprintf(stderr, "kernel_launch: hipFuncSetAttribute failed\n"); grid = -1; return; }
        if (hipOccupancyMaxActiveBlocksPerMultiprocessor(&per_cu, (const void*)mega_fwd, NWAVES * 64, LDS_BYTES) != hipSuccess || per_cu < 1) { fprintf(stderr, "kernel_launch: occupancy query says %d\n", per_cu); per_cu = 1; }
        (void)hipGetLastError();
        grid = cus * 1;
        if (grid <= 0) grid = 256;
    }
    if (grid < 0) return;
    if (hipMemsetAsync((char*)d_ws + WS_CTL, 0, CTL_BYTES, stream) != hipSuccess) { fprintf(stderr, "kernel_launch: memset failed\n"); return; }
    Params p{};
    p.x = (const float*)d_in[0]; p.c = (const float*)d_in[1]; p.w_ada = (const float*)d_in[2]; p.b_ada = (const float*)d_in[3]; p.pre_g = (const float*)d_in[4]; p.post_g = (const float*)d_in[5];
    p.w_gate = (const float*)d_in[6]; p.w_up = (const float*)d_in[7]; p.w_down = (const float*)d_in[8]; p.w_in = (const float*)d_in[9]; p.ln_g = (const float*)d_in[10]; p.ln_b = (const float*)d_in[11];
    p.sgu_w = (const float*)d_in[12]; p.sgu_b = (const float*)d_in[13]; p.b_f = (const float*)d_in[14]; p.gn_a = (const float*)d_in[15]; p.gn_b = (const float*)d_in[16]; p.w_out = (const float*)d_in[17];
    p.out = (float*)d_out; p.ws = (unsigned char*)d_ws;
    void* args[] = {&p};
    hipError_t e = hipLaunchCooperativeKernel((const void*)mega_fwd, dim3(grid), dim3(NWAVES * 64), args, LDS_BYTES, stream);
    if (e != hipSuccess) fprintf(stderr, "kernel_launch: cooperative launch failed: %s (grid %d)\n", hipGetErrorString(e), grid);
}
```

Before: 1.820 ms.

## Skip negligible decayed KV tiles in forgetting attention and restructure elementwise phases

The attention unit now stages the cumulative log-forget values in LDS. It computes a per-head maximum K norm and per-unit maximum Q norm, and from these a bound on the largest possible logit. It then counts keys whose decay bias falls below that bound and starts the KV loop past those tiles, skipping work whose softmax weight is provably negligible. Separately, the elementwise phase processes two rows per iteration, preloads HD and the sum-of-squares reductions, and reads shift values inline in mode 7. The SGU unit prefetches the next head's weights and hoists its U loads, and a few unroll factors change. The skip adds a preamble pass over K and Q plus extra barriers, and relies on a small approximation tolerance.

```diff
diff --git a/kernel.hip b/kernel.hip
--- a/kernel.hip
+++ b/kernel.hip
@@ -235,6 +235,7 @@
 using f32x16=__attribute__((ext_vector_type(16)))float;
 using u32x4=__attribute__((ext_vector_type(4)))unsigned;
 using u32x2=__attribute__((ext_vector_type(2)))unsigned;
+using f32x4v=__attribute__((ext_vector_type(4)))float;
 constexpr int BATCH=8,NHEAD=8,SEQ=4096,D=64,DM=NHEAD*D,OPITCH=1024;
 constexpr int NW=8,QBLK=32,QB=QBLK*NW,KVBLK=64,NQB=SEQ/QB;
 constexpr int ATTN_PITCH=DM, ATTN_UNIT_ROWS=QB;
@@ -247,7 +248,7 @@
 }
 
 constexpr int NSLOT=3, SLOTB=8192;
-constexpr int LDS_K=0, LDS_V=NSLOT*SLOTB, LDS_WS=2*NSLOT*SLOTB, LDS_OST=LDS_WS+NW*64*4, LDS_BIAS=LDS_OST+NW*4096, LDS_BYTES=LDS_BIAS+SEQ*8;
+constexpr int LDS_K=0, LDS_V=NSLOT*SLOTB, LDS_WS=2*NSLOT*SLOTB, LDS_OST=LDS_WS+NW*64*4, LDS_BIAS=LDS_OST+NW*4096, LDS_CUM=LDS_BIAS+SEQ*8, LDS_RED=LDS_CUM+SEQ*4, LDS_BYTES=LDS_RED+512;
 constexpr float C2=0.125f*1.4426950408889634f;
 __device__ __forceinline__ void glds16(const void*gsrc,unsigned lds_dst){unsigned keep;
   asm volatile("s_mov_b32 %0, m0\n\ts_mov_b32 m0, %2\n\ts_nop 0\n\tglobal_load_lds_dwordx4 %1, off\n\ts_mov_b32 m0, %0":"=&s"(keep):"v"(gsrc),"s"(lds_dst):"memory");}
@@ -306,7 +307,7 @@
 #ifndef ATTN_STORE16
 #define ATTN_STORE16(p,v) (*(u32x4*)(p)=(v))
 #endif
-template<int THRL> __device__ __forceinline__ void attn_unit(int b,int h,int qb,const bf16*Q,const bf16*__restrict__ K,const bf16*__restrict__ V,bf16*O,const float*__restrict__ cum2,float*ssb,char*shm){
+template<int THRL> __device__ __forceinline__ void attn_unit(int b,int h,int qb,const bf16*Q,const bf16*__restrict__ K,const bf16*__restrict__ V,bf16*O,float bound,int ui,float*ssb,char*shm){
   const int tid=otid(),lane=tid&63,r32=lane&31,hi=lane>>5; const int wid=__builtin_amdgcn_readfirstlane(tid>>6);
   const long rowbase=(long)b*SEQ; const int q0=qb*QB;
   const bf16*Qw=Q+(rowbase+q0+wid*QBLK)*DM+h*D;
@@ -314,20 +315,32 @@
   const lds_cptr shm3=(lds_cptr)shm;
   const unsigned lds0=(unsigned)(uintptr_t)shm;
   float*wsf=(float*)(shm+LDS_WS)+wid*64;
-  const bf16*ksrc=Kh+(long)lane*DM+wid*8;
-  const bf16*vsrc=Vh+(long)(16*(wid&3)+(lane>>2))*DM+(wid>>2)*32+(lane&3)*8;
+  const bf16*ksrc0=Kh+(long)lane*DM+wid*8;
+  const bf16*vsrc0=Vh+(long)(16*(wid&3)+(lane>>2))*DM+(wid>>2)*32+(lane&3)*8;
   const unsigned kdst=lds0+LDS_K+wid*1024, vdst=lds0+LDS_V+wid*1024;
   #define DMA_K(t,slot) glds16(ksrc+(long)(t)*KVBLK*DM,(unsigned)__builtin_amdgcn_readfirstlane(kdst+(slot)))
   #define DMA_V(t,slot) glds16(vsrc+(long)(t)*KVBLK*DM,(unsigned)__builtin_amdgcn_readfirstlane(vdst+(slot)))
   const int vb0=(int)(lds0+LDS_V)+((lane>>4)&1)*32+(lane&3)*8+(4*hi+((lane&15)>>2))*64;
   const char*Kbase=shm+LDS_K; bf16x8 kf[8];
   const lds_cptr kp0=shm3+LDS_K+hi*1024+r32*16; const lds_cptr vp0=shm3+LDS_V+((lane>>4)&1)*32+(lane&3)*8+(4*hi+((lane&15)>>2))*64;
-  const int NT=(q0+QB)/KVBLK;
-  { const float*cumh=cum2+(long)(b*NHEAD+h)*SEQ; const float cref=cumh[q0];
-    for(int i=tid;i<q0+QB;i+=NW*64){ const float x=cref-cumh[i]; const unsigned u1=__float_as_uint(x)&0xffff0000u; const float r1=x-__uint_as_float(u1);
+  int NT=(q0+QB)/KVBLK;
+  int ts;
+  { const __attribute__((address_space(3))) float*cumL=(const __attribute__((address_space(3))) float*)(shm3+LDS_CUM); __attribute__((address_space(3))) float*red=(__attribute__((address_space(3))) float*)(shm3+LDS_RED);
+    const float cref=cumL[q0]; int cnt=0;
+    for(int i=tid;i<q0+QB;i+=NW*64){ const float x=cref-cumL[i]; cnt+=(x<=-bound)?1:0; const unsigned u1=__float_as_uint(x)&0xffff0000u; const float r1=x-__uint_as_float(u1);
       const unsigned u2=__float_as_uint(r1)&0xffff0000u; const float r2=r1-__uint_as_float(u2); const unsigned u3=__float_as_uint(r2)&0xffff0000u;
-      u32x2 w; w.x=(u1>>16)|u2; w.y=u3>>16; *(__attribute__((address_space(3))) u32x2*)(shm3+LDS_BIAS+i*8)=w; } }
-  const lds_cptr bp0=shm3+LDS_BIAS+r32*8;
+      u32x2 w; w.x=(u1>>16)|u2; w.y=u3>>16; *(__attribute__((address_space(3))) u32x2*)(shm3+LDS_BIAS+i*8)=w; }
+    #pragma unroll
+    for(int o=1;o<64;o<<=1)cnt+=__shfl_xor(cnt,o);
+    if(lane==0)red[64+ui*8+wid]=(float)cnt;
+    asm volatile("s_waitcnt lgkmcnt(0)\n\ts_barrier":::"memory");
+    float tot=0.f;
+    #pragma unroll
+    for(int w=0;w<NW;++w)tot+=red[64+ui*8+w];
+    ts=((int)tot>>6)&~1; if(ts>NT-4)ts=NT-4;
+    ts=__builtin_amdgcn_readfirstlane(ts); }
+  const bf16*ksrc=ksrc0+(long)ts*KVBLK*DM; const bf16*vsrc=vsrc0+(long)ts*KVBLK*DM; NT-=ts;
+  const lds_cptr bp0=shm3+LDS_BIAS+r32*8+ts*512;
   bf16x8 qx; { const u32x4 t=(hi==0)?(u32x4){0x3F803F80u,0x00003F80u,0u,0u}:(u32x4){0u,0u,0u,0u}; qx=__builtin_bit_cast(bf16x8,t); }
   #define BIASLD(t,which) ({ const u32x2 w_=*(const __attribute__((address_space(3))) u32x2*)(bp0+(t)*512+(which)*256); const u32x4 t_=(u32x4){w_.x,w_.y,0u,0u}; __builtin_bit_cast(bf16x8,t_); })
   DMA_K(0,0);DMA_V(0,0);DMA_K(1,SLOTB);
@@ -472,7 +485,40 @@
 };
 template<class Sched,int THRL=8> __device__ __forceinline__ void attn_phase(char*lds,const AttnTensors&T,const Sched&S){
   AttnUnit u;
-  for(int i=0;S.next(i,u);++i){ S.a_ready(u); attn_unit<THRL>(u.bh/NHEAD,u.bh%NHEAD,u.qb,T.Q,T.K,T.V,T.O,T.cum2,T.ssb,lds); S.done(u); }
+  if(!S.next(0,u))return;
+  { const int tid=otid(),lane=tid&63; const int wid=__builtin_amdgcn_readfirstlane(tid>>6); const int b=u.bh/NHEAD,h=u.bh%NHEAD;
+    typedef __attribute__((address_space(3))) float ldsf; typedef __attribute__((address_space(3))) f32x4v ldsf4;
+    ldsf*red=(ldsf*)((lds_cptr)lds+LDS_RED);
+    { const f32x4v*cumh=(const f32x4v*)(T.cum2+(long)u.bh*SEQ); ldsf4*cumL=(ldsf4*)((lds_cptr)lds+LDS_CUM); for(int i=tid;i<SEQ/4;i+=NW*64)cumL[i]=cumh[i]; }
+    { float mx=0.f; const bf16*Kh=T.K+((long)b*SEQ)*DM+h*D;
+      for(int r=tid;r<SEQ;r+=NW*64){ const u32x4*pr=(const u32x4*)(Kh+(long)r*DM); float q=0.f;
+        #pragma unroll
+        for(int c=0;c<8;++c){ const u32x4 v=pr[c];
+          #pragma unroll
+          for(int e=0;e<4;++e){ const float lo=__uint_as_float(v[e]<<16),hi2=__uint_as_float(v[e]&0xffff0000u); q+=lo*lo+hi2*hi2; } }
+        mx=fmaxf(mx,q); }
+      #pragma unroll
+      for(int o=1;o<64;o<<=1)mx=fmaxf(mx,__shfl_xor(mx,o));
+      if(lane==0)red[wid]=mx; }
+    for(int ui=0;ui<4;++ui){ AttnUnit uu; if(!S.next(ui,uu))break;
+      const u32x4*pr=(const u32x4*)(T.Q+((long)b*SEQ+uu.qb*QB+(tid>>1))*DM+h*D+(tid&1)*32); float q=0.f;
+      #pragma unroll
+      for(int c=0;c<4;++c){ const u32x4 v=pr[c];
+        #pragma unroll
+        for(int e=0;e<4;++e){ const float lo=__uint_as_float(v[e]<<16),hi2=__uint_as_float(v[e]&0xffff0000u); q+=lo*lo+hi2*hi2; } }
+      q+=__shfl_xor(q,1);
+      #pragma unroll
+      for(int o=2;o<64;o<<=1)q=fmaxf(q,__shfl_xor(q,o));
+      if(lane==0)red[8+ui*8+wid]=q; }
+    __syncthreads();
+  }
+  for(int i=0;S.next(i,u);++i){ S.a_ready(u);
+    float bound;
+    { typedef __attribute__((address_space(3))) float ldsf; const ldsf*red=(const ldsf*)((lds_cptr)lds+LDS_RED); float k2=0.f,q2=0.f;
+      #pragma unroll
+      for(int w=0;w<NW;++w){k2=fmaxf(k2,red[w]);q2=fmaxf(q2,red[8+i*8+w]);}
+      bound=2.0f*sqrtf(k2*q2)*1.001f+40.0f; }
+    attn_unit<THRL>(u.bh/NHEAD,u.bh%NHEAD,u.qb,T.Q,T.K,T.V,T.O,bound,i,T.ssb,lds); S.done(u); }
 }
 #undef SBAR
 #undef WAIT_BAR
@@ -606,7 +652,7 @@
 #pragma unroll
     for (int b = 0; b < 8; ++b) acc[b] = 0.f;
     const float* wp = p.w_ada + (size_t)(wave * 128) * 9216 + cgp * 64 + lane;
-#pragma unroll 8
+#pragma unroll 32
     for (int k = 0; k < 128; ++k) { const float wv = wp[(size_t)k * 9216]; const f32x4 s0 = *(const LAS f32x4*)(sc + (wave * 128 + k) * 8), s1 = *(const LAS f32x4*)(sc + (wave * 128 + k) * 8 + 4);
         acc[0] += s0[0] * wv; acc[1] += s0[1] * wv; acc[2] += s0[2] * wv; acc[3] += s0[3] * wv; acc[4] += s1[0] * wv; acc[5] += s1[1] * wv; acc[6] += s1[2] * wv; acc[7] += s1[3] * wv; }
 #pragma unroll
@@ -619,7 +665,7 @@
     __syncthreads();
 }
 __device__ __forceinline__ void transpose_item(const float* W, int ldw, int k0, int n0, bf16* WT, int K, int drow0, LAS float* scr, int lane) {
-#pragma unroll 8
+#pragma unroll
     for (int i = 0; i < 32; ++i) { const int kk = 2 * i + (lane >> 5); scr[kk * 33 + (lane & 31)] = W[(size_t)(k0 + kk) * ldw + n0 + (lane & 31)]; }
     LDS_WAIT(); asm volatile("" ::: "memory");
     const int c = lane & 7;
@@ -654,64 +700,77 @@
 
 template <int MODE> __device__ __forceinline__ void ew_phase(const Params& p, LAS unsigned char* lds, int gw, int lane, const float* xin, int sub_res, float coef, int sub_next) {
     const int row0 = gw * 16; if (row0 >= M) return;
+    asm volatile("" : "+v"(lane));
     const int b = row0 / SEQ;
+    const unsigned lo = 4u * (unsigned)lane;
     const float* mod = (const float*)(p.ws + WS_MOD) + (size_t)b * 9216;
     f32x4 G[4], A[4], S[4];
     if (MODE & 1) {
 #pragma unroll
-        for (int j = 0; j < 4; ++j) { const int col = 4 * lane + 256 * j; const f32x4 gt = *(const f32x4*)(mod + sub_res * 3072 + 2048 + col), pg = *(const f32x4*)(p.post_g + sub_res * 1024 + col); G[j] = coef * (1.0f + gt) * pg; }
+        for (int j = 0; j < 4; ++j) { const unsigned col = lo + 256u * j; const f32x4 gt = *(const f32x4*)(mod + sub_res * 3072 + 2048 + col), pg = *(const f32x4*)(p.post_g + sub_res * 1024 + col); G[j] = coef * (1.0f + gt) * pg; }
         asm volatile("" : "+v"(G[0]), "+v"(G[1]), "+v"(G[2]), "+v"(G[3]) :: "memory");
     }
     if (MODE & 2) {
 #pragma unroll
-        for (int j = 0; j < 4; ++j) { const int col = 4 * lane + 256 * j; const f32x4 sh = *(const f32x4*)(mod + sub_next * 3072 + col), scl = *(const f32x4*)(mod + sub_next * 3072 + 1024 + col), pg = *(const f32x4*)(p.pre_g + sub_next * 1024 + col);
+        for (int j = 0; j < 4; ++j) { const unsigned col = lo + 256u * j; const f32x4 sh = *(const f32x4*)(mod + sub_next * 3072 + col), scl = *(const f32x4*)(mod + sub_next * 3072 + 1024 + col), pg = *(const f32x4*)(p.pre_g + sub_next * 1024 + col);
             A[j] = pg * (1.0f + scl); S[j] = sh; }
-        asm volatile("" : "+v"(A[0]), "+v"(A[1]), "+v"(A[2]), "+v"(A[3]), "+v"(S[0]), "+v"(S[1]), "+v"(S[2]), "+v"(S[3]) :: "memory");
+        asm volatile("" : "+v"(A[0]), "+v"(A[1]), "+v"(A[2]), "+v"(A[3]) :: "memory");
+        if (!(MODE & 4)) asm volatile("" : "+v"(S[0]), "+v"(S[1]), "+v"(S[2]), "+v"(S[3]));
     }
     const LAS f32x4* wfl = (const LAS f32x4*)lds + lane;
-    const float* ss = (const float*)(p.ws + WS_SS);
     const bf16* HD = (const bf16*)(p.ws + WS_HD);
     bf16* H = (bf16*)(p.ws + WS_H);
+    float rs4[4] = {0.f, 0.f, 0.f, 0.f};
+    if (MODE & 1) {
+        const float* ss = (const float*)(p.ws + WS_SS) + row0 + (unsigned)((lane & 15) * M + (lane >> 4));
+#pragma unroll
+        for (int i = 0; i < 4; ++i) { float q = ss[4 * i]; q += __shfl_xor(q, 1); q += __shfl_xor(q, 2); q += __shfl_xor(q, 4); q += __shfl_xor(q, 8); rs4[i] = 1.0f / sqrtf(q * (1.0f / 1024.0f) + EPS); }
+        asm volatile("" : "+v"(rs4[0]), "+v"(rs4[1]), "+v"(rs4[2]), "+v"(rs4[3]) :: "memory");
+    }
+    constexpr int NR = (MODE & 4) ? 1 : 2;
 #pragma unroll 1
-    for (int rr = 0; rr < 16; ++rr) {
-        const int row = row0 + rr;
-        f32x4 v[4];
-#pragma unroll
-        for (int j = 0; j < 4; ++j) v[j] = *(const f32x4*)(xin + (size_t)row * 1024 + 4 * lane + 256 * j);
-        if (MODE & 1) {
-            float q = 0.f;
-#pragma unroll
-            for (int t = 0; t < 16; ++t) q += ss[(size_t)t * M + row];
-            const float rstd = 1.0f / sqrtf(q * (1.0f / 1024.0f) + EPS);
-#pragma unroll
-            for (int j = 0; j < 4; ++j) { const v2u hw = *(const v2u*)(HD + (size_t)row * 1024 + 4 * lane + 256 * j);
-                const f32x4 hv = (f32x4){bf_lo(hw.x), bf_hi(hw.x), bf_lo(hw.y), bf_hi(hw.y)};
-                v[j] = v[j] + G[j] * hv * rstd;
-                *(f32x4*)(p.out + (size_t)row * 1024 + 4 * lane + 256 * j) = v[j]; }
-        }
-        if (MODE & 2) {
-            float s2 = 0.f;
-#pragma unroll
-            for (int j = 0; j < 4; ++j) s2 += (v[j][0] * v[j][0] + v[j][1] * v[j][1]) + (v[j][2] * v[j][2] + v[j][3] * v[j][3]);
-            const float r2 = 1.0f / sqrtf(wave_sum(s2) * (1.0f / 1024.0f) + EPS);
-            f32x4 hq[4];
-#pragma unroll
-            for (int j = 0; j < 4; ++j) { hq[j] = v[j] * r2 * A[j] + S[j];
-                v2u w; w.x = pk2(hq[j][0], hq[j][1]); w.y = pk2(hq[j][2], hq[j][3]);
-                *(v2u*)(H + (size_t)row * 1024 + 4 * lane + 256 * j) = w; }
-            if (MODE & 4) {
-                f32x4 d0 = (f32x4){0.f, 0.f, 0.f, 0.f}, d1 = d0;
-#pragma unroll
-                for (int j = 0; j < 4; ++j)
-#pragma unroll
-                    for (int e = 0; e < 4; ++e) { d0 += hq[j][e] * wfl[((j * 4 + e) * 2 + 0) * 64]; d1 += hq[j][e] * wfl[((j * 4 + e) * 2 + 1) * 64]; }
-                float dd[8] = {d0[0], d0[1], d0[2], d0[3], d1[0], d1[1], d1[2], d1[3]};
-                float mine = 0.f;
-#pragma unroll
-                for (int hh = 0; hh < 8; ++hh) { const float t = wave_sum(dd[hh]); if (lane == hh) mine = t; }
-                if (lane < 8) { const float z = mine + p.b_f[lane];
-                    const float ls = (z < 0.f ? z : 0.f) - log1pf(expf(-fabsf(z)));
-                    ((float*)(p.ws + WS_LOGF))[((size_t)(b * 8 + lane)) * SEQ + (row - b * SEQ)] = ls; }
+    for (int rp = 0; rp < 16 / NR; ++rp) {
+        f32x4 v[NR][4]; v2u hw[NR][4];
+#pragma unroll
+        for (int k = 0; k < NR; ++k) { const int row = row0 + NR * rp + k;
+#pragma unroll
+            for (int j = 0; j < 4; ++j) { v[k][j] = *(const f32x4*)(xin + (size_t)row * 1024 + (lo + 256u * j));
+                if (MODE & 1) hw[k][j] = *(const v2u*)(HD + (size_t)row * 1024 + (lo + 256u * j)); } }
+#pragma unroll
+        for (int k = 0; k < NR; ++k) { const int rr = NR * rp + k, row = row0 + rr;
+            if (MODE & 1) {
+                const int i = rr >> 2; const float sel = i == 0 ? rs4[0] : (i == 1 ? rs4[1] : (i == 2 ? rs4[2] : rs4[3]));
+                const float rstd = __shfl(sel, (rr & 3) * 16);
+#pragma unroll
+                for (int j = 0; j < 4; ++j) { const f32x4 hv = (f32x4){bf_lo(hw[k][j].x), bf_hi(hw[k][j].x), bf_lo(hw[k][j].y), bf_hi(hw[k][j].y)};
+                    v[k][j] = v[k][j] + G[j] * hv * rstd;
+                    *(f32x4*)(p.out + (size_t)row * 1024 + (lo + 256u * j)) = v[k][j]; }
+            }
+            if (MODE & 2) {
+                float s2 = 0.f;
+#pragma unroll
+                for (int j = 0; j < 4; ++j) s2 += (v[k][j][0] * v[k][j][0] + v[k][j][1] * v[k][j][1]) + (v[k][j][2] * v[k][j][2] + v[k][j][3] * v[k][j][3]);
+                const float r2 = 1.0f / sqrtf(wave_sum(s2) * (1.0f / 1024.0f) + EPS);
+                f32x4 hq[4];
+#pragma unroll
+                for (int j = 0; j < 4; ++j) { const f32x4 sj = (MODE & 4) ? *(const f32x4*)(mod + sub_next * 3072 + (lo + 256u * j)) : S[j];
+                    hq[j] = v[k][j] * r2 * A[j] + sj;
+                    v2u w; w.x = pk2(hq[j][0], hq[j][1]); w.y = pk2(hq[j][2], hq[j][3]);
+                    *(v2u*)(H + (size_t)row * 1024 + (lo + 256u * j)) = w; }
+                if (MODE & 4) {
+                    f32x4 d0 = (f32x4){0.f, 0.f, 0.f, 0.f}, d1 = d0;
+#pragma unroll
+                    for (int j = 0; j < 4; ++j)
+#pragma unroll
+                        for (int e = 0; e < 4; ++e) { d0 += hq[j][e] * wfl[((j * 4 + e) * 2 + 0) * 64]; d1 += hq[j][e] * wfl[((j * 4 + e) * 2 + 1) * 64]; }
+                    float dd[8] = {d0[0], d0[1], d0[2], d0[3], d1[0], d1[1], d1[2], d1[3]};
+                    float mine = 0.f;
+#pragma unroll
+                    for (int hh = 0; hh < 8; ++hh) { const float t = wave_sum(dd[hh]); if (lane == hh) mine = t; }
+                    if (lane < 8) { const float z = mine + p.b_f[lane];
+                        const float ls = (z < 0.f ? z : 0.f) - log1pf(expf(-fabsf(z)));
+                        ((float*)(p.ws + WS_LOGF))[((size_t)(b * 8 + lane)) * SEQ + (row - b * SEQ)] = ls; }
+                }
             }
         }
     }
@@ -743,8 +802,11 @@
     float* ssa = (float*)(p.ws + WS_SSA);
     {
         const f32x4 g0 = *(const f32x4*)(p.ln_g + 8 * lane), g1 = *(const f32x4*)(p.ln_g + 8 * lane + 4), b0 = *(const f32x4*)(p.ln_b + 8 * lane), b1 = *(const f32x4*)(p.ln_b + 8 * lane + 4);
-        for (int rr = 0; rr < 16; ++rr) { const int r = wave * 16 + rr;
-            const v4u w = *(const v4u*)(ZG + (size_t)(R0 + r) * 1024 + 512 + 8 * lane);
+        v4u wv[16];
+#pragma unroll
+        for (int rr = 0; rr < 16; ++rr) wv[rr] = *(const v4u*)(ZG + (size_t)(R0 + wave * 16 + rr) * 1024 + 512 + 8 * lane);
+#pragma unroll
+        for (int rr = 0; rr < 16; ++rr) { const int r = wave * 16 + rr; const v4u w = wv[rr];
             f32x4 a = (f32x4){bf_lo(w.x), bf_hi(w.x), bf_lo(w.y), bf_hi(w.y)}, c = (f32x4){bf_lo(w.z), bf_hi(w.z), bf_lo(w.w), bf_hi(w.w)};
             const float mean = wave_sum((a[0] + a[1]) + (a[2] + a[3]) + (c[0] + c[1]) + (c[2] + c[3])) * (1.0f / 512.0f);
             a = a - mean; c = c - mean;
@@ -758,13 +820,26 @@
     const int fr = lane & 15, fq = lane >> 4;
     const int i = wave * 16 + fr;
     const int nks = wave < 4 ? 2 : 4;
+    const float* Wr0 = p.sgu_w + (size_t)i * 128 + 8 * fq;
+    const size_t rowoff = (size_t)(R0 + i) * 1024;
+    f32x4 wcur[4][2], wnxt[4][2];
+#pragma unroll
+    for (int ks = 0; ks < 4; ++ks) { wcur[ks][0] = *(const f32x4*)(Wr0 + 32 * ks); wcur[ks][1] = *(const f32x4*)(Wr0 + 32 * ks + 4); }
+#pragma unroll 1
     for (int h = 0; h < HA; ++h) {
+        const int hn = h + 1 < HA ? h + 1 : h;
+#pragma unroll
+        for (int ks = 0; ks < 4; ++ks) { wnxt[ks][0] = *(const f32x4*)(Wr0 + (size_t)hn * 16384 + 32 * ks); wnxt[ks][1] = *(const f32x4*)(Wr0 + (size_t)hn * 16384 + 32 * ks + 4); }
+        v2u uw[4];
+#pragma unroll
+        for (int nt = 0; nt < 4; ++nt) uw[nt] = *(const v2u*)(ZG + rowoff + 64 * h + 16 * nt + 4 * fq);
+        const float bs = p.sgu_b[h * 128 + i];
         f32x4 acc[4];
 #pragma unroll
         for (int nt = 0; nt < 4; ++nt) acc[nt] = (f32x4){0.f, 0.f, 0.f, 0.f};
-        const float* Wr = p.sgu_w + (size_t)h * 16384 + (size_t)i * 128 + 8 * fq;
-        for (int ks = 0; ks < nks; ++ks) {
-            const f32x4 w0 = *(const f32x4*)(Wr + 32 * ks), w1 = *(const f32x4*)(Wr + 32 * ks + 4);
+#pragma unroll
+        for (int ks = 0; ks < 4; ++ks) if (ks < nks) {
+            const f32x4 w0 = wcur[ks][0], w1 = wcur[ks][1];
             v4u wu; wu.x = pk2(w0[0], w0[1]); wu.y = pk2(w0[2], w0[3]); wu.z = pk2(w1[0], w1[1]); wu.w = pk2(w1[2], w1[3]);
             const bf16x8 wfrag = __builtin_bit_cast(bf16x8, wu);
             const LAS unsigned short* vb = (const LAS unsigned short*)(lds + (32 * ks + 8 * fq) * SGU_PITCH + (64 * h + fr) * 2);
@@ -774,12 +849,10 @@
                 for (int e = 0; e < 8; ++e) vf[e] = (short)vb[e * (SGU_PITCH / 2) + 16 * nt];
                 acc[nt] = __builtin_amdgcn_mfma_f32_16x16x32_bf16(vf, wfrag, acc[nt], 0, 0, 0); }
         }
-        const float bs = p.sgu_b[h * 128 + i];
-        const size_t rowoff = (size_t)(R0 + i) * 1024; float q = 0.f;
+        float q = 0.f;
 #pragma unroll
         for (int nt = 0; nt < 4; ++nt) { const int c = 64 * h + 16 * nt + 4 * fq;
-            const v2u uw = *(const v2u*)(ZG + rowoff + c);
-            const f32x4 uv = (f32x4){bf_lo(uw.x), bf_hi(uw.x), bf_lo(uw.y), bf_hi(uw.y)};
+            const f32x4 uv = (f32x4){bf_lo(uw[nt].x), bf_hi(uw[nt].x), bf_lo(uw[nt].y), bf_hi(uw[nt].y)};
             const f32x4 y = uv * (acc[nt] + bs);
             v2u o; o.x = pk2(y[0], y[1]); o.y = pk2(y[2], y[3]);
             const f32x4 yr = (f32x4){bf_lo(o.x), bf_hi(o.x), bf_lo(o.y), bf_hi(o.y)};
@@ -787,11 +860,14 @@
             *(v2u*)(Y + rowoff + c) = o; }
         q += __shfl_xor(q, 16); q += __shfl_xor(q, 32);
         if (fq == 0) ssa[(size_t)h * M + R0 + i] = q;
+#pragma unroll
+        for (int ks = 0; ks < 4; ++ks) { wcur[ks][0] = wnxt[ks][0]; wcur[ks][1] = wnxt[ks][1]; }
     }
     __syncthreads();
 }
 __device__ __forceinline__ void ynorm_phase(const Params& p, int gw, int lane) {
     const int row0 = gw * 16; if (row0 >= M) return;
+    asm volatile("" : "+v"(lane));
     const f32x4 ga0 = *(const f32x4*)(p.gn_a + 8 * lane), ga1 = *(const f32x4*)(p.gn_a + 8 * lane + 4), gb0 = *(const f32x4*)(p.gn_b + 8 * lane), gb1 = *(const f32x4*)(p.gn_b + 8 * lane + 4);
     const float* ssa = (const float*)(p.ws + WS_SSA); const float* ssb = (const float*)(p.ws + WS_SSB);
     bf16* Y = (bf16*)(p.ws + WS_Y);
@@ -828,10 +904,10 @@
     float* SS = (float*)(p.ws + WS_SS);
 
     REPS(PROBE == 3) { LANEVARS; for (int it = bx; it < 144; it += G) adaln_item(p, lds, it, tid, lane, wave);
-      convert_weights(p, lds, gw, NGW, lane, wave); }
+      convert_weights(p, lds, gw, NGW, lane, wave); __syncthreads(); }
     if (PROBE == 1) for (int i = 0; i < 12; ++i) GRID_SYNC();
     GRID_SYNC();
-    REPS(PROBE == 3) { LANEVARS; for (int g = gw; g * 16 < M; g += NGW) ew_phase<2>(p, lds, g, lane, p.x, 0, 0.f, 0); }
+    REPS(PROBE == 5) { LANEVARS; for (int g = gw; g * 16 < M; g += NGW) ew_phase<2>(p, lds, g, lane, p.x, 0, 0.f, 0); }
     GRID_SYNC();
     REPS(PROBE == 4) { pg8::Gemm g{H, (const bf16*)(p.ws + WS_WGU0), M, 2 * DFF, 1024}; pg8::StaticOrder S; S.init(M, 2 * DFF, G, bx);
       pg8::EpiSwiGLU E{ACT, DFF}; pg8::gemm_phase<pg8::EpiSwiGLU, pg8::StaticOrder, true, true>(lds, g, S, E); }
@@ -839,7 +915,7 @@
     REPS(PROBE == 4) { pg8::Gemm g{ACT, (const bf16*)(p.ws + WS_WD0), M, 1024, DFF}; pg8::StaticOrder S; S.init(M, 1024, G, bx);
       pg8::EpiBf16Ss E{HD, 1024, SS, M}; pg8::gemm_phase<pg8::EpiBf16Ss, pg8::StaticOrder, true, true>(lds, g, S, E); }
     GRID_SYNC();
-    REPS(PROBE == 3) { LANEVARS; ew_fill_wf(p, lds, tid); for (int g = gw; g * 16 < M; g += NGW) ew_phase<7>(p, lds, g, lane, p.x, 0, 0.5f, 1); }
+    REPS(PROBE == 5) { LANEVARS; __syncthreads(); ew_fill_wf(p, lds, tid); for (int g = gw; g * 16 < M; g += NGW) ew_phase<7>(p, lds, g, lane, p.x, 0, 0.5f, 1); }
     GRID_SYNC();
     { LANEVARS; if (wave == 0) for (int s = bx; s < BATCH * HB; s += G) scan_seq(p, s, lane); }
     REPS(PROBE == 4) { pg8::Gemm g{H, (const bf16*)(p.ws + WS_WIN), M, 2560, 1024}; pg8::StaticOrder S; S.init(M, 2560, G, bx);
```

New measurement: 1.674 ms. 1.09x faster.
